# Optimization experiments

Measured on AMD Instinct MI355X. Metric: run time of the kernel, lower is better.

Reference implementation:

```python
"""Hybrid interleaved diffusion / flow-matching backbone over latent tokens with an un-noised context prefix.

Inputs:  x (BATCH, SEQ, D_MODEL) noisy latent tokens on a GRID_W-wide grid; c (BATCH, D_MODEL) conditioning;
         ctx (BATCH, CTX_LEN, D_MODEL) context tokens; c_ctx (D_MODEL,) learned context modulation vector;
         per-layer weights (see setup_inputs).
Output:  (BATCH, SEQ, D_MODEL) latent stream after DEPTH layers and a final RMSNorm.
Layer i uses token mixer (i mod 3): 0 = multi-head latent attention, 1 = windowed GQA with sinks,
2 = 2-D neighbourhood attention; every layer is followed by a squared-ReLU MLP.
"""
import jax, jax.numpy as jnp
from jax import lax

D_MODEL = 1024
BATCH = 8
SEQ = 8192
DEPTH = 4

GRID_W = 64
CTX_LEN = 256
N_MIXERS = 3
N_A_LAYERS = (DEPTH + 2) // 3
N_B_LAYERS = (DEPTH + 1) // 3
N_C_LAYERS = DEPTH // 3

D_FF = 4 * D_MODEL
N_MOD = 6
EPS = 1e-6
ROPE_BASE = 10000.0
Q_BLOCK = 128
NEG_INF = -1e30

MLA_HEADS = 16
MLA_Q_RANK = 256
MLA_KV_RANK = 128
MLA_NOPE = 64
MLA_ROPE = 32
MLA_V = 64

SWA_Q_HEADS = 16
SWA_KV_HEADS = 4
SWA_HEAD_DIM = 64
SWA_WINDOW = 128
SWA_BLOCK = 128

NA_HEADS = 16
NA_HEAD_DIM = 64
NA_ROWS = 8
NA_COLS = 16


def rmsnorm(x, g):
    x32 = x.astype(jnp.float32)
    y = x32 * lax.rsqrt(jnp.mean(x32 * x32, axis=-1, keepdims=True) + EPS)
    return (y * g.astype(jnp.float32)).astype(x.dtype)


def modulate(h, shift, scale):
    return h * (1 + scale) + shift


def axial_rope_angles(n_tokens, rot_dim):
    t = jnp.arange(n_tokens, dtype=jnp.int32)
    row = (t // GRID_W).astype(jnp.float32)
    col = (t % GRID_W).astype(jnp.float32)
    n_freq = rot_dim // 4
    inv_freq = ROPE_BASE ** (-jnp.arange(n_freq, dtype=jnp.float32) / n_freq)
    ang = jnp.concatenate([row[:, None] * inv_freq, col[:, None] * inv_freq], axis=-1)
    return jnp.cos(ang), jnp.sin(ang)


def apply_rope(x, cos, sin):
    x32 = x.astype(jnp.float32).reshape(x.shape[:-1] + (x.shape[-1] // 2, 2))
    x1, x2 = x32[..., 0], x32[..., 1]
    c = cos[None, :, None, :]
    s = sin[None, :, None, :]
    out = jnp.stack([x1 * c - x2 * s, x1 * s + x2 * c], axis=-1)
    return out.reshape(x.shape).astype(x.dtype)


def ctx_attention(q, k, v, scale):
    s = jnp.einsum('bqhd,bkhd->bhqk', q, k, preferred_element_type=jnp.float32) * scale
    p = jax.nn.softmax(s, axis=-1).astype(v.dtype)
    return jnp.einsum('bhqk,bkhd->bqhd', p, v)


def mla_queries(q_lat, qa_g, w_qb, rope):
    b, n, _ = q_lat.shape
    q = (rmsnorm(q_lat, qa_g) @ w_qb).reshape(b, n, MLA_HEADS, MLA_NOPE + MLA_ROPE)
    q_nope, q_pe = q[..., :MLA_NOPE], q[..., MLA_NOPE:]
    if rope is not None:
        q_pe = apply_rope(q_pe, rope[0], rope[1])
    return jnp.concatenate([q_nope, q_pe], axis=-1)


def mla_keys_values(kv_lat, k_pe, kva_g, w_kvb, rope):
    b, n, _ = kv_lat.shape
    kv = (rmsnorm(kv_lat, kva_g) @ w_kvb).reshape(b, n, MLA_HEADS, MLA_NOPE + MLA_V)
    k_nope, v = kv[..., :MLA_NOPE], kv[..., MLA_NOPE:]
    k_pe = k_pe[:, :, None, :]
    if rope is not None:
        k_pe = apply_rope(k_pe, rope[0], rope[1])
    k = jnp.concatenate([k_nope, jnp.broadcast_to(k_pe, k_nope.shape[:-1] + (MLA_ROPE,))], axis=-1)
    return k, v


def mixer_mla(h, hc, w_in, qa_g, w_qb, kva_g, w_kvb, w_o, need_ctx):
    b, n, _ = h.shape
    L = hc.shape[1]
    scale = (MLA_NOPE + MLA_ROPE) ** -0.5
    rope = axial_rope_angles(n, MLA_ROPE)
    q_lat, kv_lat, k_pe = jnp.split(h @ w_in, [MLA_Q_RANK, MLA_Q_RANK + MLA_KV_RANK], axis=-1)
    q = mla_queries(q_lat, qa_g, w_qb, rope)
    k, v = mla_keys_values(kv_lat, k_pe, kva_g, w_kvb, rope)
    if need_ctx:
        qc_lat, kvc_lat, kc_pe = jnp.split(hc @ w_in, [MLA_Q_RANK, MLA_Q_RANK + MLA_KV_RANK], axis=-1)
    else:
        kvc_lat, kc_pe = jnp.split(hc @ w_in[:, MLA_Q_RANK:], [MLA_KV_RANK], axis=-1)
    kc, vc = mla_keys_values(kvc_lat, kc_pe, kva_g, w_kvb, None)
    k_all = jnp.concatenate([kc, k], axis=1)
    v_all = jnp.concatenate([vc, v], axis=1)
    nb = n // Q_BLOCK
    qb = q.reshape(b, nb, Q_BLOCK, MLA_HEADS, MLA_NOPE + MLA_ROPE).transpose(1, 0, 2, 3, 4)

    def block(qi):
        s = jnp.einsum('bqhd,bkhd->bhqk', qi, k_all, preferred_element_type=jnp.float32) * scale
        p = jax.nn.softmax(s, axis=-1).astype(v_all.dtype)
        return jnp.einsum('bhqk,bkhd->bqhd', p, v_all)

    o = lax.map(block, qb)
    y = o.transpose(1, 0, 2, 3, 4).reshape(b, n, MLA_HEADS * MLA_V) @ w_o
    yc = None
    if need_ctx:
        qc = mla_queries(qc_lat, qa_g, w_qb, None)
        yc = ctx_attention(qc, kc, vc, scale).reshape(b, L, MLA_HEADS * MLA_V) @ w_o
    return y, yc


def mixer_swa(h, hc, w_qkv, sink, w_o, need_ctx):
    b, n, _ = h.shape
    L = hc.shape[1]
    grp = SWA_Q_HEADS // SWA_KV_HEADS
    dq = SWA_Q_HEADS * SWA_HEAD_DIM
    dkv = SWA_KV_HEADS * SWA_HEAD_DIM
    scale = SWA_HEAD_DIM ** -0.5
    cos, sin = axial_rope_angles(n, SWA_HEAD_DIM)
    q, k, v = jnp.split(h @ w_qkv, [dq, dq + dkv], axis=-1)
    q = apply_rope(q.reshape(b, n, SWA_Q_HEADS, SWA_HEAD_DIM), cos, sin)
    q = q.reshape(b, n, SWA_KV_HEADS, grp, SWA_HEAD_DIM)
    k = apply_rope(k.reshape(b, n, SWA_KV_HEADS, SWA_HEAD_DIM), cos, sin)
    v = v.reshape(b, n, SWA_KV_HEADS, SWA_HEAD_DIM)
    kc, vc = jnp.split(hc @ w_qkv[:, dq:], [dkv], axis=-1)
    kc = kc.reshape(b, L, SWA_KV_HEADS, SWA_HEAD_DIM)
    vc = vc.reshape(b, L, SWA_KV_HEADS, SWA_HEAD_DIM)
    sink_g = sink.astype(jnp.float32).reshape(SWA_KV_HEADS, grp)
    pad = ((0, 0), (SWA_BLOCK, SWA_BLOCK), (0, 0), (0, 0))
    kp = jnp.pad(k, pad)
    vp = jnp.pad(v, pad)
    n_band = 3 * SWA_BLOCK

    def block(bi):
        start = bi * SWA_BLOCK
        qi = lax.dynamic_slice_in_dim(q, start, SWA_BLOCK, axis=1)
        ki = lax.dynamic_slice_in_dim(kp, start, n_band, axis=1)
        vi = lax.dynamic_slice_in_dim(vp, start, n_band, axis=1)
        qpos = start + jnp.arange(SWA_BLOCK)
        kpos = start - SWA_BLOCK + jnp.arange(n_band)
        valid = (kpos >= 0)[None, :] & (kpos < n)[None, :] & (jnp.abs(qpos[:, None] - kpos[None, :]) <= SWA_WINDOW)
        s_loc = jnp.einsum('bqhgd,bkhd->bhgqk', qi, ki, preferred_element_type=jnp.float32) * scale
        s_loc = jnp.where(valid, s_loc, NEG_INF)
        s_ctx = jnp.einsum('bqhgd,bkhd->bhgqk', qi, kc, preferred_element_type=jnp.float32) * scale
        s_sink = jnp.broadcast_to(sink_g[None, :, :, None, None], s_loc.shape[:-1] + (1,))
        p = jax.nn.softmax(jnp.concatenate([s_loc, s_ctx, s_sink], axis=-1), axis=-1)
        p_loc = p[..., :n_band].astype(v.dtype)
        p_ctx = p[..., n_band:n_band + L].astype(v.dtype)
        return (jnp.einsum('bhgqk,bkhd->bqhgd', p_loc, vi)
                + jnp.einsum('bhgqk,bkhd->bqhgd', p_ctx, vc))

    o = lax.map(block, jnp.arange(n // SWA_BLOCK))
    y = o.transpose(1, 0, 2, 3, 4, 5).reshape(b, n, dq) @ w_o
    yc = None
    if need_ctx:
        qc = (hc @ w_qkv[:, :dq]).reshape(b, L, SWA_KV_HEADS, grp, SWA_HEAD_DIM)
        s = jnp.einsum('bqhgd,bkhd->bhgqk', qc, kc, preferred_element_type=jnp.float32) * scale
        s_sink = jnp.broadcast_to(sink_g[None, :, :, None, None], s.shape[:-1] + (1,))
        p = jax.nn.softmax(jnp.concatenate([s, s_sink], axis=-1), axis=-1)[..., :L].astype(vc.dtype)
        yc = jnp.einsum('bhgqk,bkhd->bqhgd', p, vc).reshape(b, L, dq) @ w_o
    return y, yc


def mixer_na(h, hc, w_qkv, rel_bias, w_o, need_ctx):
    b, n, _ = h.shape
    L = hc.shape[1]
    rows = n // GRID_W
    kh = min(NA_ROWS, rows)
    dm = NA_HEADS * NA_HEAD_DIM
    scale = NA_HEAD_DIM ** -0.5
    q, k, v = jnp.split(h @ w_qkv, [dm, 2 * dm], axis=-1)
    grid = (b, rows, GRID_W, NA_HEADS, NA_HEAD_DIM)
    q, k, v = q.reshape(grid), k.reshape(grid), v.reshape(grid)
    kc, vc = jnp.split(hc @ w_qkv[:, dm:], [dm], axis=-1)
    kc = kc.reshape(b, L, NA_HEADS, NA_HEAD_DIM)
    vc = vc.reshape(b, L, NA_HEADS, NA_HEAD_DIM)
    col = jnp.arange(GRID_W)
    col_start = jnp.clip(col - NA_COLS // 2, 0, GRID_W - NA_COLS)
    col_valid = (col[None, :] >= col_start[:, None]) & (col[None, :] < col_start[:, None] + NA_COLS)
    dc_idx = jnp.clip(col[None, :] - col[:, None] + NA_COLS - 1, 0, 2 * NA_COLS - 2)
    bias_cols = rel_bias.astype(jnp.float32)[:, :, dc_idx]
    bias_cols = jnp.where(col_valid, bias_cols, NEG_INF)

    def row_block(r):
        rs = jnp.clip(r - kh // 2, 0, rows - kh)
        qi = lax.dynamic_index_in_dim(q, r, axis=1, keepdims=False)
        ki = lax.dynamic_slice_in_dim(k, rs, kh, axis=1)
        vi = lax.dynamic_slice_in_dim(v, rs, kh, axis=1)
        dr_idx = rs + jnp.arange(kh) - r + NA_ROWS - 1
        bias = jnp.take(bias_cols, dr_idx, axis=1).transpose(0, 2, 1, 3)
        s_loc = jnp.einsum('bqhd,bjkhd->bhqjk', qi, ki, preferred_element_type=jnp.float32) * scale + bias[None]
        s_loc = s_loc.reshape(b, NA_HEADS, GRID_W, kh * GRID_W)
        s_ctx = jnp.einsum('bqhd,blhd->bhql', qi, kc, preferred_element_type=jnp.float32) * scale
        p = jax.nn.softmax(jnp.concatenate([s_loc, s_ctx], axis=-1), axis=-1)
        p_loc = p[..., :kh * GRID_W].reshape(b, NA_HEADS, GRID_W, kh, GRID_W).astype(v.dtype)
        p_ctx = p[..., kh * GRID_W:].astype(v.dtype)
        return (jnp.einsum('bhqjk,bjkhd->bqhd', p_loc, vi)
                + jnp.einsum('bhql,blhd->bqhd', p_ctx, vc))

    o = lax.map(row_block, jnp.arange(rows))
    y = o.transpose(1, 0, 2, 3, 4).reshape(b, n, dm) @ w_o
    yc = None
    if need_ctx:
        qc = (hc @ w_qkv[:, :dm]).reshape(b, L, NA_HEADS, NA_HEAD_DIM)
        yc = ctx_attention(qc, kc, vc, scale).reshape(b, L, dm) @ w_o
    return y, yc


def sq_relu_mlp(h, w1, w2):
    return jnp.square(jax.nn.relu(h @ w1)) @ w2


def setup_inputs(seed: int = 0) -> dict:
    key = jax.random.key(seed)
    ks = jax.random.split(key, 24)

    def w(k, shape, fan_in, gain=1.0):
        return jax.random.normal(k, shape, jnp.float32) * (gain * fan_in ** -0.5)

    def gn(k, shape):
        return 1.0 + 0.05 * jax.random.normal(k, shape, jnp.float32)

    D = D_MODEL
    return {
        'x': jax.random.normal(ks[0], (BATCH, SEQ, D), jnp.float32),
        'c': jax.random.normal(ks[1], (BATCH, D), jnp.float32),
        'ctx': jax.random.normal(ks[2], (BATCH, CTX_LEN, D), jnp.float32),
        'c_ctx': jax.random.normal(ks[3], (D,), jnp.float32),
        'ada_w': w(ks[4], (DEPTH, D, N_MOD * D), D, 0.5),
        'ada_b': 0.02 * jax.random.normal(ks[5], (DEPTH, N_MOD * D), jnp.float32),
        'norm_mix_g': gn(ks[6], (DEPTH, D)),
        'norm_mlp_g': gn(ks[7], (DEPTH, D)),
        'norm_out_g': gn(ks[8], (D,)),
        'mlp_w1': w(ks[9], (DEPTH, D, D_FF), D),
        'mlp_w2': w(ks[10], (DEPTH, D_FF, D), D_FF),
        'mla_w_in': w(ks[11], (N_A_LAYERS, D, MLA_Q_RANK + MLA_KV_RANK + MLA_ROPE), D),
        'mla_qa_g': gn(ks[12], (N_A_LAYERS, MLA_Q_RANK)),
        'mla_w_qb': w(ks[13], (N_A_LAYERS, MLA_Q_RANK, MLA_HEADS * (MLA_NOPE + MLA_ROPE)), MLA_Q_RANK),
        'mla_kva_g': gn(ks[14], (N_A_LAYERS, MLA_KV_RANK)),
        'mla_w_kvb': w(ks[15], (N_A_LAYERS, MLA_KV_RANK, MLA_HEADS * (MLA_NOPE + MLA_V)), MLA_KV_RANK),
        'mla_w_o': w(ks[16], (N_A_LAYERS, MLA_HEADS * MLA_V, D), MLA_HEADS * MLA_V),
        'swa_w_qkv': w(ks[17], (N_B_LAYERS, D, (SWA_Q_HEADS + 2 * SWA_KV_HEADS) * SWA_HEAD_DIM), D),
        'swa_sink': 0.5 * jax.random.normal(ks[18], (N_B_LAYERS, SWA_Q_HEADS), jnp.float32),
        'swa_w_o': w(ks[19], (N_B_LAYERS, SWA_Q_HEADS * SWA_HEAD_DIM, D), SWA_Q_HEADS * SWA_HEAD_DIM),
        'na_w_qkv': w(ks[20], (N_C_LAYERS, D, 3 * NA_HEADS * NA_HEAD_DIM), D),
        'na_rel_bias': 0.5 * jax.random.normal(ks[21], (N_C_LAYERS, NA_HEADS, 2 * NA_ROWS - 1, 2 * NA_COLS - 1), jnp.float32),
        'na_w_o': w(ks[22], (N_C_LAYERS, NA_HEADS * NA_HEAD_DIM, D), NA_HEADS * NA_HEAD_DIM),
    }


def reference(x, c, ctx, c_ctx, ada_w, ada_b, norm_mix_g, norm_mlp_g, norm_out_g, mlp_w1, mlp_w2,
              mla_w_in, mla_qa_g, mla_w_qb, mla_kva_g, mla_w_kvb, mla_w_o,
              swa_w_qkv, swa_sink, swa_w_o, na_w_qkv, na_rel_bias, na_w_o):
    D = D_MODEL
    c_act = jax.nn.silu(c)
    cc_act = jax.nn.silu(c_ctx)
    for i in range(DEPTH):
        need_ctx = i < DEPTH - 1
        mod = c_act @ ada_w[i] + ada_b[i]
        sh1, sc1, g1, sh2, sc2, g2 = jnp.split(mod[:, None, :], N_MOD, axis=-1)
        n_mod_c = N_MOD if need_ctx else 3
        mod_c = cc_act @ ada_w[i][:, :n_mod_c * D] + ada_b[i][:n_mod_c * D]
        mods_c = jnp.split(mod_c, n_mod_c, axis=-1)
        h = modulate(rmsnorm(x, norm_mix_g[i]), sh1, sc1)
        hc = modulate(rmsnorm(ctx, norm_mix_g[i]), mods_c[0], mods_c[1])
        kind, j = i % N_MIXERS, i // N_MIXERS
        if kind == 0:
            y, yc = mixer_mla(h, hc, mla_w_in[j], mla_qa_g[j], mla_w_qb[j], mla_kva_g[j], mla_w_kvb[j], mla_w_o[j], need_ctx)
        elif kind == 1:
            y, yc = mixer_swa(h, hc, swa_w_qkv[j], swa_sink[j], swa_w_o[j], need_ctx)
        else:
            y, yc = mixer_na(h, hc, na_w_qkv[j], na_rel_bias[j], na_w_o[j], need_ctx)
        x = x + g1 * y
        x = x + g2 * sq_relu_mlp(modulate(rmsnorm(x, norm_mlp_g[i]), sh2, sc2), mlp_w1[i], mlp_w2[i])
        if need_ctx:
            ctx = ctx + mods_c[2] * yc
            hc2 = modulate(rmsnorm(ctx, norm_mlp_g[i]), mods_c[3], mods_c[4])
            ctx = ctx + mods_c[5] * sq_relu_mlp(hc2, mlp_w1[i], mlp_w2[i])
    return rmsnorm(x, norm_out_g)
```

## Files before the change

kernel.hip:

```cpp
#include <hip/hip_runtime.h>
#include <hip/hip_cooperative_groups.h>
#include <cstdio>
#include <cstdint>
namespace cg = cooperative_groups;

#define LAS __attribute__((address_space(3)))
typedef unsigned short bf16_t;
typedef short bf16x8 __attribute__((ext_vector_type(8)));
typedef float f32x4 __attribute__((ext_vector_type(4)));
typedef float f32x16 __attribute__((ext_vector_type(16)));
typedef unsigned u32x4 __attribute__((ext_vector_type(4)));
typedef unsigned u32x2 __attribute__((ext_vector_type(2)));

constexpr int NB = 8, SEQ = 8192, DM = 1024, CTX = 256, FF = 4096;
constexpr int ML = NB * SEQ;
constexpr int MC = NB * CTX;
constexpr int MT = ML + MC;
constexpr int KVLEN = CTX + SEQ;
constexpr float EPS = 1e-6f;
constexpr float LOG2E = 1.4426950408889634f;

__device__ __forceinline__ unsigned cvtpk(float lo, float hi) {
    typedef float f2 __attribute__((ext_vector_type(2))); typedef __bf16 b2 __attribute__((ext_vector_type(2)));
    f2 v = {lo, hi}; b2 b = __builtin_convertvector(v, b2); return __builtin_bit_cast(unsigned, b);
}
__device__ __forceinline__ int lane_id() { int l; asm volatile("v_mbcnt_lo_u32_b32 %0, -1, 0\n\tv_mbcnt_hi_u32_b32 %0, -1, %0" : "=v"(l)); return l; }
__device__ __forceinline__ float shfl_xor_l(float v, int mask, int lane) { return __int_as_float(__builtin_amdgcn_ds_bpermute((lane ^ mask) << 2, __float_as_int(v))); }
__device__ __forceinline__ int perm16(int x) { return 8 * ((x >> 2) & 1) + (x & 3) + 4 * (x >> 3); }

namespace pg8 {
constexpr int BM = 256, BK = 64, HALF = 128, HTB = HALF * BK * 2, STAGE_BYTES = 8 * HTB, NXCD = 8, WGM = 8;
__host__ __device__ __forceinline__ int lds_byte(int r, int c) { const int st = (r >> 4) * 2 + (c >> 5), rr = r & 15, cc = c & 31, ob = rr * 64 + cc * 2; return st * 1024 + (ob ^ (((ob >> 9) & 1) << 5)); }
__host__ __device__ __forceinline__ void stage_rc(int b, int& R, int& C) { const int st = b / 1024, sb = b % 1024, swz = sb ^ (((sb >> 9) & 1) << 5); R = (st >> 1) * 16 + swz / 64; C = (st & 1) * 32 + (swz % 64) / 2; }
__host__ __device__ __forceinline__ int perm32(int rho) { const int n = rho >> 4, i = rho & 15; return 8 * (i >> 2) + 4 * n + (i & 3); }

struct Unit { int pm, pn; };
struct Gemm { const bf16_t* A; const bf16_t* Bt; int M, N, K, lda, ldb; };

struct StaticOrder {
    int nM, nN, nwg, G, c;
    __device__ void init(int M, int N, int G_, int c_) { nM = M / BM; nN = N / BM; nwg = nM * nN; G = G_; c = c_; }
    __device__ bool next(int i, Unit& u) const {
        const long L = (long)i * G + c; if (L >= nwg) return false;
        int wgid = (int)L; { const int q = nwg / NXCD, r = nwg % NXCD, xcd = wgid % NXCD, off = wgid / NXCD; wgid = (xcd < r ? xcd * (q + 1) : r * (q + 1) + (xcd - r) * q) + off; }
        const int nig = WGM * nN, gid = wgid / nig, fm = gid * WGM, gsz = (nM - fm) < WGM ? (nM - fm) : WGM;
        u.pm = fm + ((wgid % nig) % gsz); u.pn = (wgid % nig) / gsz; return true;
    }
};

template <class Epi, class Sched, bool ALIGN_EPI>
__device__ __forceinline__ void gemm_phase(LAS unsigned char* lds, const Gemm g, const Sched& S, const Epi& E, int wave_s) {
    int tid_l = wave_s * 64 + lane_id(); asm volatile("" : "+v"(tid_l));
    const int tid = tid_l, wid = __builtin_amdgcn_readfirstlane(tid >> 6), lane = tid & 63, wr = wid >> 2, wc = wid & 3, fr = lane & 15, fq = lane >> 4;
    const int K = g.K, nt = K / BK;
    unsigned voffA[2], voffB[2];
#pragma unroll
    for (int i = 0; i < 2; ++i) { int R, C; stage_rc(tid * 16 + i * 8192, R, C); const int Rb = Epi::PERM ? ((R & ~31) + perm32(R & 31)) : R;
        voffA[i] = (unsigned)(R * g.lda + C) * 2u; voffB[i] = (unsigned)(Rb * g.ldb + C) * 2u; }
    const size_t kstep = (size_t)(BK * 2);
    const size_t hstepA = (size_t)HALF * g.lda * 2, hstepB = (size_t)HALF * g.ldb * 2;
    const size_t tstepA = 2 * hstepA, tstepB = 2 * hstepB;
    const unsigned ldsw = (unsigned)wid * 1024u;
    const int aoff = lds_byte(wr * 64 + fr, fq * 8), boff = lds_byte(wc * 32 + fr, fq * 8);
#define PG8_SA(b, h) (((b) * 2 + (h)) * HTB)
#define PG8_SB(b, h) ((4 + (b) * 2 + (h)) * HTB)
#define PG8_STAGE(bufoff, gbase, voff) do { _Pragma("unroll") for (int _i = 0; _i < 2; ++_i) \
        __builtin_amdgcn_global_load_lds((const unsigned*)((const char*)(gbase) + (voff)[_i]), (LAS unsigned*)(lds + (bufoff) + ldsw + _i * 8192), 16, 0, 0); } while (0)
#define PG8_LDA(dst, b, h) do { _Pragma("unroll") for (int m = 0; m < 4; ++m) _Pragma("unroll") for (int k = 0; k < 2; ++k) dst[m][k] = *(const LAS bf16x8*)(lds + PG8_SA(b, h) + aoff + m * 2048 + k * 1024); } while (0)
#define PG8_LDB(dst, b, h) do { _Pragma("unroll") for (int n = 0; n < 2; ++n) _Pragma("unroll") for (int k = 0; k < 2; ++k) dst[n][k] = *(const LAS bf16x8*)(lds + PG8_SB(b, h) + boff + n * 2048 + k * 1024); } while (0)
#define PG8_MMA(ai, bj, At, Bt) do { __builtin_amdgcn_s_setprio(1); _Pragma("unroll") for (int m = 0; m < 4; ++m) _Pragma("unroll") for (int n = 0; n < 2; ++n) _Pragma("unroll") for (int k = 0; k < 2; ++k) \
        acc[ai][bj][m][n] = __builtin_amdgcn_mfma_f32_16x16x32_bf16(Bt[n][k], At[m][k], acc[ai][bj][m][n], 0, 0, 0); __builtin_amdgcn_s_setprio(0); } while (0)
#define PG8_WAIT_V(n) asm volatile("s_waitcnt vmcnt(" #n ")" ::: "memory")
#define PG8_WAIT_L(n) asm volatile("s_waitcnt lgkmcnt(" #n ")" ::: "memory")
#define PG8_BAR __builtin_amdgcn_s_barrier()
#define PG8_SCHED __builtin_amdgcn_sched_barrier(0)
    Unit cur, nxt; int ui = 0;
    if (!S.next(0, cur)) return;
    f32x4 acc[2][2][4][2];
#pragma unroll
    for (int a = 0; a < 2; ++a)
#pragma unroll
        for (int b = 0; b < 2; ++b)
#pragma unroll
            for (int m = 0; m < 4; ++m)
#pragma unroll
                for (int n = 0; n < 2; ++n) acc[a][b][m][n] = (f32x4){0.f, 0.f, 0.f, 0.f};
    bf16x8 At[4][2], B0[2][2], B1[2][2];
    const char* cA = (const char*)g.A + (size_t)cur.pm * tstepA; const char* cB = (const char*)g.Bt + (size_t)cur.pn * tstepB;
    PG8_STAGE(PG8_SB(0, 0), cB, voffB); PG8_STAGE(PG8_SB(0, 1), cB + hstepB, voffB); PG8_STAGE(PG8_SA(0, 0), cA, voffA); PG8_STAGE(PG8_SA(0, 1), cA + hstepA, voffA);
    if (wr == 1) PG8_BAR;
    PG8_WAIT_V(2); PG8_BAR;
    PG8_STAGE(PG8_SB(1, 0), cB + kstep, voffB); PG8_STAGE(PG8_SA(1, 0), cA + kstep, voffA); PG8_STAGE(PG8_SB(1, 1), cB + hstepB + kstep, voffB);
    PG8_WAIT_V(6); PG8_BAR;
    for (;;) {
        const bool has_next = S.next(ui + 1, nxt);
        const char* nA = has_next ? (const char*)g.A + (size_t)nxt.pm * tstepA : cA; const char* nB = has_next ? (const char*)g.Bt + (size_t)nxt.pn * tstepB : cB;
        for (int t = 0; t < nt; t += 2) {
            const bool last = (t == nt - 2);
            const char* a1 = cA + (size_t)(t + 1) * kstep;
            const char* a2 = last ? nA : cA + (size_t)(t + 2) * kstep; const char* b2 = last ? nB : cB + (size_t)(t + 2) * kstep;
            const char* a3 = a2 + kstep; const char* b3 = b2 + kstep;
            PG8_LDB(B0, 0, 0); PG8_LDB(B1, 0, 1); PG8_SCHED; PG8_LDA(At, 0, 0); PG8_STAGE(PG8_SA(1, 1), a1 + hstepA, voffA);
            PG8_WAIT_V(8); PG8_WAIT_L(0); PG8_BAR; PG8_MMA(0, 0, At, B0); PG8_MMA(0, 1, At, B1); PG8_BAR; PG8_SCHED;
            PG8_LDA(At, 0, 1); PG8_STAGE(PG8_SB(0, 0), b2, voffB); PG8_STAGE(PG8_SB(0, 1), b2 + hstepB, voffB); PG8_STAGE(PG8_SA(0, 0), a2, voffA);
            PG8_WAIT_V(8); PG8_WAIT_L(0); PG8_BAR; PG8_MMA(1, 0, At, B0); PG8_MMA(1, 1, At, B1); PG8_BAR; PG8_SCHED;
            PG8_LDB(B0, 1, 0); PG8_LDB(B1, 1, 1); PG8_SCHED; PG8_LDA(At, 1, 0); PG8_STAGE(PG8_SA(0, 1), a2 + hstepA, voffA);
            PG8_WAIT_V(8); PG8_WAIT_L(0); PG8_BAR; PG8_MMA(0, 0, At, B0); PG8_MMA(0, 1, At, B1); PG8_BAR; PG8_SCHED;
            PG8_LDA(At, 1, 1); PG8_STAGE(PG8_SB(1, 0), b3, voffB); PG8_STAGE(PG8_SB(1, 1), b3 + hstepB, voffB); PG8_STAGE(PG8_SA(1, 0), a3, voffA);
            PG8_WAIT_V(8); PG8_WAIT_L(0); PG8_BAR; PG8_MMA(1, 0, At, B0); PG8_MMA(1, 1, At, B1); PG8_BAR; PG8_SCHED;
        }
        if constexpr (ALIGN_EPI) { if (wr == 0) PG8_BAR; }
        E(acc, cur, wr, wc, fr, fq);
        if (!has_next) break;
#pragma unroll
        for (int a = 0; a < 2; ++a)
#pragma unroll
            for (int b = 0; b < 2; ++b)
#pragma unroll
                for (int m = 0; m < 4; ++m)
#pragma unroll
                    for (int n = 0; n < 2; ++n) acc[a][b][m][n] = (f32x4){0.f, 0.f, 0.f, 0.f};
        cur = nxt; cA = nA; cB = nB; ++ui;
        if constexpr (ALIGN_EPI) { if (wr == 1) PG8_BAR; }
    }
    PG8_WAIT_V(0);
    if constexpr (!ALIGN_EPI) { if (wr == 0) PG8_BAR; }
    PG8_BAR;
#undef PG8_SA
#undef PG8_SB
#undef PG8_STAGE
#undef PG8_LDA
#undef PG8_LDB
#undef PG8_MMA
#undef PG8_WAIT_V
#undef PG8_WAIT_L
#undef PG8_BAR
#undef PG8_SCHED
}
}

typedef const f32x4 (&AccRef)[2][2][4][2];

__device__ __forceinline__ void rope8(float (&v)[8], const float* tab) {
    const f32x4 t0 = *(const f32x4*)tab, t1 = *(const f32x4*)(tab + 4);
    float x1, x2;
    x1 = v[0]; x2 = v[1]; v[0] = x1 * t0[0] - x2 * t0[1]; v[1] = x1 * t0[1] + x2 * t0[0];
    x1 = v[2]; x2 = v[3]; v[2] = x1 * t0[2] - x2 * t0[3]; v[3] = x1 * t0[3] + x2 * t0[2];
    x1 = v[4]; x2 = v[5]; v[4] = x1 * t1[0] - x2 * t1[1]; v[5] = x1 * t1[1] + x2 * t1[0];
    x1 = v[6]; x2 = v[7]; v[6] = x1 * t1[2] - x2 * t1[3]; v[7] = x1 * t1[3] + x2 * t1[2];
}
__device__ __forceinline__ u32x4 pack8(const float (&v)[8]) { u32x4 w; w.x = cvtpk(v[0], v[1]); w.y = cvtpk(v[2], v[3]); w.z = cvtpk(v[4], v[5]); w.w = cvtpk(v[6], v[7]); return w; }

template <int MODE> struct EpiProj {
    static constexpr bool PERM = true;
    bf16_t* Q; bf16_t* K; bf16_t* VT; const float* rope; const float* ssq; float qscale;
    __device__ __forceinline__ void operator()(AccRef acc, const pg8::Unit& u, int wr, int wc, int fr_, int fq_) const {
        int lane_e = lane_id(); asm volatile("" : "+v"(lane_e)); const int fr = lane_e & 15, fq = lane_e >> 4; (void)fr_; (void)fq_;
        constexpr int LDQ = (MODE == 0) ? 1536 : 1024, NQ = (MODE == 0) ? 1536 : (MODE == 1 ? 0 : 1024);
        constexpr int LDK = (MODE == 2) ? 256 : 1024, NK = LDK, VCOLS = LDK;
#pragma unroll
        for (int ai = 0; ai < 2; ++ai)
#pragma unroll
            for (int m = 0; m < 4; ++m) {
                const int row = u.pm * 256 + ai * 128 + wr * 64 + m * 16 + fr;
                const bool isctx = row >= ML; const int rc = row - ML;
                const int b = isctx ? (rc >> 8) : (row >> 13);
                const int tok = row & 8191;
                const int kpos = isctx ? (rc & 255) : 256 + tok;
                const size_t kvrow = (size_t)b * KVLEN + kpos;
                const int vpos = (kpos & ~15) | perm16(kpos & 15);
                float rs = 1.f; if (MODE <= 1) rs = rsqrtf(ssq[row] * (MODE == 0 ? 1.f / 256.f : 1.f / 128.f) + EPS);
#pragma unroll
                for (int bj = 0; bj < 2; ++bj) {
                    const int col = u.pn * 256 + bj * 128 + wc * 32 + 8 * fq;
                    float v[8];
#pragma unroll
                    for (int j = 0; j < 4; ++j) { v[j] = acc[ai][bj][m][0][j] * rs; v[4 + j] = acc[ai][bj][m][1][j] * rs; }
                    if (MODE == 2) { if (!isctx && col < 1280) rope8(v, rope + ((size_t)tok * 32 + ((col & 63) >> 1)) * 2); }
                    if (MODE == 0) { const int c96 = col % 96; if (!isctx && c96 >= 64) rope8(v, rope + ((size_t)tok * 16 + ((c96 - 64) >> 1)) * 2); }
                    bool isv; int kc;
                    if (MODE == 1) { const int within = col & 127; isv = within >= 64; kc = (col >> 7) * 64 + (within & 63); }
                    else { isv = col >= NQ + NK; kc = isv ? col - NQ - NK : col - NQ; }
                    if (MODE != 1 && col < NQ) {
#pragma unroll
                        for (int j = 0; j < 8; ++j) v[j] *= qscale;
                        *(u32x4*)(Q + (size_t)row * LDQ + col) = pack8(v);
                    } else if (MODE != 0 && !isv) {
                        *(u32x4*)(K + kvrow * LDK + kc) = pack8(v);
                    } else if (MODE != 0) {
                        bf16_t* vp = VT + ((size_t)(b * VCOLS + kc)) * KVLEN + vpos;
#pragma unroll
                        for (int j = 0; j < 8; ++j) vp[(size_t)j * KVLEN] = (bf16_t)(cvtpk(v[j], 0.f) & 0xffffu);
                    }
                }
            }
    }
};

struct EpiLat {
    static constexpr bool PERM = true;
    bf16_t* lat; float* ssq_q; float* ssq_kv; bf16_t* KPE; const float* rope;
    __device__ __forceinline__ void operator()(AccRef acc, const pg8::Unit& u, int wr, int wc, int fr_, int fq_) const {
        int lane_e = lane_id(); asm volatile("" : "+v"(lane_e)); const int fr = lane_e & 15, fq = lane_e >> 4; (void)fr_; (void)fq_;
#pragma unroll
        for (int ai = 0; ai < 2; ++ai)
#pragma unroll
            for (int m = 0; m < 4; ++m) {
                const int row = u.pm * 256 + ai * 128 + wr * 64 + m * 16 + fr;
                const bool isctx = row >= ML; const int rc = row - ML;
                const int b = isctx ? (rc >> 8) : (row >> 13);
                const int tok = row & 8191;
                const int kpos = isctx ? (rc & 255) : 256 + tok;
                const size_t kvrow = (size_t)b * KVLEN + kpos;
                float ss = 0.f;
#pragma unroll
                for (int bj = 0; bj < 2; ++bj) {
                    const int col = u.pn * 256 + bj * 128 + wc * 32 + 8 * fq;
                    float v[8];
#pragma unroll
                    for (int j = 0; j < 4; ++j) { v[j] = acc[ai][bj][m][0][j]; v[4 + j] = acc[ai][bj][m][1][j]; }
                    if (col < 384) {
#pragma unroll
                        for (int j = 0; j < 8; ++j) ss += v[j] * v[j];
                        *(u32x4*)(lat + (size_t)row * 512 + col) = pack8(v);
                    } else if (col < 416) {
                        if (!isctx) rope8(v, rope + ((size_t)tok * 16 + ((col - 384) >> 1)) * 2);
                        *(u32x4*)(KPE + kvrow * 32 + (col - 384)) = pack8(v);
                    }
                }
                ss += shfl_xor_l(ss, 16, lane_e); ss += shfl_xor_l(ss, 32, lane_e);
                if (fq == 0 && (u.pn == 0 || wc < 4)) unsafeAtomicAdd((u.pn == 0 ? ssq_q : ssq_kv) + row, ss);
            }
    }
};

struct EpiResid {
    static constexpr bool PERM = false;
    const float* xin_l; const float* xin_c; float* xout_l; float* xout_c; const float* gate;
    __device__ __forceinline__ void operator()(AccRef acc, const pg8::Unit& u, int wr, int wc, int fr_, int fq_) const {
        int lane_e = lane_id(); asm volatile("" : "+v"(lane_e)); const int fr = lane_e & 15, fq = lane_e >> 4; (void)fr_; (void)fq_;
#pragma unroll
        for (int ai = 0; ai < 2; ++ai)
#pragma unroll
            for (int m = 0; m < 4; ++m) {
                const int row = u.pm * 256 + ai * 128 + wr * 64 + m * 16 + fr;
                const bool isctx = row >= ML;
                const float* xi = isctx ? xin_c + (size_t)(row - ML) * DM : xin_l + (size_t)row * DM;
                float* xo = isctx ? xout_c + (size_t)(row - ML) * DM : xout_l + (size_t)row * DM;
                const float* gp = gate + (isctx ? 8 : (row >> 13)) * 6144;
#pragma unroll
                for (int bj = 0; bj < 2; ++bj)
#pragma unroll
                    for (int n = 0; n < 2; ++n) {
                        const int col = u.pn * 256 + bj * 128 + wc * 32 + 16 * n + 4 * fq;
                        const f32x4 x = *(const f32x4*)(xi + col), gv = *(const f32x4*)(gp + col);
                        *(f32x4*)(xo + col) = x + gv * acc[ai][bj][m][n];
                    }
            }
    }
};

struct EpiSqRelu {
    static constexpr bool PERM = true;
    bf16_t* O; int ldc;
    __device__ __forceinline__ void operator()(AccRef acc, const pg8::Unit& u, int wr, int wc, int fr_, int fq_) const {
        int lane_e = lane_id(); asm volatile("" : "+v"(lane_e)); const int fr = lane_e & 15, fq = lane_e >> 4; (void)fr_; (void)fq_;
#pragma unroll
        for (int ai = 0; ai < 2; ++ai)
#pragma unroll
            for (int m = 0; m < 4; ++m) {
                const int row = u.pm * 256 + ai * 128 + wr * 64 + m * 16 + fr;
#pragma unroll
                for (int bj = 0; bj < 2; ++bj) {
                    const int col = u.pn * 256 + bj * 128 + wc * 32 + 8 * fq;
                    float v[8];
#pragma unroll
                    for (int j = 0; j < 4; ++j) { float a = fmaxf(acc[ai][bj][m][0][j], 0.f), c = fmaxf(acc[ai][bj][m][1][j], 0.f); v[j] = a * a; v[4 + j] = c * c; }
                    *(u32x4*)(O + (size_t)row * ldc + col) = pack8(v);
                }
            }
    }
};

constexpr int KP = 208, VP = 144;
constexpr int KT_BYTES = 64 * KP, VT_BYTES = 64 * VP, ABUF = KT_BYTES + VT_BYTES;
constexpr int ATT_BIAS_OFF = 2 * ABUF;
struct AttnP { const bf16_t* Q; const bf16_t* K; const bf16_t* KPE; const bf16_t* VT; bf16_t* O; const float* sink; const float* bias; int nunits; };

template <int VAR>
__device__ __forceinline__ void attn_phase(LAS unsigned char* lds, const AttnP P, int vcu, int G, int wave_s) {
    constexpr int ND0 = (VAR == 0) ? 6 : 4;
    constexpr int QPITCH = (VAR == 0) ? 1536 : 1024, QH = (VAR == 0) ? 96 : 64;
    constexpr int KPITCH = (VAR == 1) ? 256 : 1024, VCOLS = (VAR == 1) ? 256 : 1024;
    int tid_l = wave_s * 64 + lane_id(); asm volatile("" : "+v"(tid_l));
    const int tid = tid_l, lane = tid & 63, r32 = lane & 31, hi = lane >> 5;
    const int w = __builtin_amdgcn_readfirstlane(tid >> 6);
    LAS float* bias_lds = (LAS float*)(lds + ATT_BIAS_OFF);
    for (int it = 0;; ++it) {
        int u;
        if (VAR == 0 && G == 256) { u = (it < 16) ? ((it * 8 + (vcu >> 5)) * 32 + (vcu & 31)) : (4096 + (it - 16) * 256 + vcu); }
        else u = it * G + vcu;
        if (u >= P.nunits) break;
        const bool isctx = u >= 4096;
        int b, hq, hk, qrow, nt; int p_a = 0, p_b = 0;
        if (VAR == 0) {
            if (!isctx) { const int bh = u >> 5, qb = u & 31; b = bh >> 4; hq = bh & 15; qrow = b * SEQ + qb * 256 + 32 * w; nt = 132; }
            else { const int cu = u - 4096; b = cu >> 4; hq = cu & 15; qrow = ML + b * 256 + 32 * w; nt = 4; }
            hk = hq;
        } else if (VAR == 1) {
            if (!isctx) { const int blk = u & 63, hp = (u >> 6) & 7; b = u >> 9; hq = 2 * hp + (w >> 2); hk = hp >> 1; qrow = b * SEQ + blk * 128 + 32 * (w & 3);
                          const int jlo = blk == 0 ? 2 : 0, jhi = blk == 63 ? 4 : 6; nt = 4 + jhi - jlo; p_a = blk * 128 - 128 + 64 * jlo;   p_b = blk * 128 + 32 * (w & 3);   }
            else { const int cu = u - 4096, half = cu & 1, hp = (cu >> 1) & 7; b = cu >> 4; hq = 2 * hp + (w >> 2); hk = hp >> 1; qrow = ML + b * 256 + half * 128 + 32 * (w & 3); nt = 4; }
        } else {
            if (!isctx) { const int rq = u & 31; hq = (u >> 5) & 15; b = u >> 9; const int r0 = 4 * rq; qrow = b * SEQ + (r0 + (w >> 1)) * 64 + 32 * (w & 1);
                          int lo = r0 - 4; lo = lo < 0 ? 0 : (lo > 120 ? 120 : lo); int h2 = r0 - 1; h2 = h2 < 0 ? 0 : (h2 > 120 ? 120 : h2); nt = 4 + (h2 + 8 - lo); p_a = lo;   p_b = r0 + (w >> 1);   }
            else { const int cu = u - 4096; b = cu >> 4; hq = cu & 15; qrow = ML + b * 256 + 32 * w; nt = 4; }
            hk = hq;
        }
        if (VAR == 2 && !isctx) { if (tid < 465) bias_lds[tid] = P.bias[hq * 465 + tid] * LOG2E; }
        bf16x8 qf[ND0];
        { const bf16_t* qp = P.Q + (size_t)(qrow + r32) * QPITCH + hq * QH + hi * 8;
#pragma unroll
          for (int d0 = 0; d0 < ND0; ++d0) qf[d0] = *(const bf16x8*)(qp + d0 * 16); }
        float mrun = -1e30f, lrun = 0.f;
        if (VAR == 1) { mrun = P.sink[hq] * LOG2E; lrun = (hi == 0) ? 1.f : 0.f; }
        f32x16 o0 = {}, o1 = {};
        const bf16_t* kbase = P.K + ((size_t)b * KVLEN + (tid >> 3)) * KPITCH + hk * 64 + (tid & 7) * 8;
        const bf16_t* pebase = P.KPE + ((size_t)b * KVLEN + (tid >> 2)) * 32 + (tid & 3) * 8;
        const bf16_t* vbase = P.VT + ((size_t)(b * VCOLS + hk * 64 + (tid >> 3))) * KVLEN + (tid & 7) * 8;
        u32x4 kreg, pereg = {}, vreg;
#define TILE_KPOS(t) ((t) < 4 ? 64 * (t) : (VAR == 0 ? 64 * (t) : (VAR == 1 ? 256 + p_a + 64 * ((t) - 4) : 256 + 64 * (p_a + (t) - 4))))
#define TILE_LOAD(t) do { const int kp_ = TILE_KPOS(t); kreg = *(const u32x4*)(kbase + (size_t)kp_ * KPITCH); \
        if (VAR == 0 && tid < 256) pereg = *(const u32x4*)(pebase + (size_t)kp_ * 32); vreg = *(const u32x4*)(vbase + kp_); } while (0)
#define TILE_STORE(buf) do { LAS unsigned char* kb_ = lds + (buf) * ABUF; *(LAS u32x4*)(kb_ + (tid >> 3) * KP + (tid & 7) * 16) = kreg; \
        if (VAR == 0 && tid < 256) *(LAS u32x4*)(kb_ + (tid >> 2) * KP + 128 + (tid & 3) * 16) = pereg; \
        *(LAS u32x4*)(kb_ + KT_BYTES + (tid >> 3) * VP + (tid & 7) * 16) = vreg; } while (0)
        TILE_LOAD(0); TILE_STORE(0); __syncthreads();
        for (int t = 0; t < nt; ++t) {
            if (t + 1 < nt) TILE_LOAD(t + 1);
            bool need = true;
            if (VAR == 1 && t >= 4) { const int lp = p_a + 64 * (t - 4); need = (lp + 63 >= p_b - 128) && (lp <= p_b + 31 + 128); }
            if (VAR == 2 && t >= 4) { const int kr = p_a + t - 4; int rs = p_b - 4; rs = rs < 0 ? 0 : (rs > 120 ? 120 : rs); need = (kr >= rs) && (kr < rs + 8); }
            if (need) {
                const LAS unsigned char* kt = lds + (t & 1) * ABUF; const LAS unsigned char* vt = kt + KT_BYTES;
                f32x16 p0 = {}, p1 = {};
#pragma unroll
                for (int d0 = 0; d0 < ND0; ++d0) {
                    const bf16x8 k0 = *(const LAS bf16x8*)(kt + r32 * KP + d0 * 32 + hi * 16);
                    const bf16x8 k1 = *(const LAS bf16x8*)(kt + (32 + r32) * KP + d0 * 32 + hi * 16);
                    p0 = __builtin_amdgcn_mfma_f32_32x32x16_bf16(k0, qf[d0], p0, 0, 0, 0);
                    p1 = __builtin_amdgcn_mfma_f32_32x32x16_bf16(k1, qf[d0], p1, 0, 0, 0);
                }
                if (VAR == 1 && t >= 4) {
                    const int d0_ = p_a + 64 * (t - 4) - (p_b + r32) + 4 * hi + 128;
#pragma unroll
                    for (int r = 0; r < 16; ++r) { const int dd = d0_ + (r & 3) + 8 * (r >> 2);
                        if ((unsigned)dd > 256u) p0[r] = -1e30f; if ((unsigned)(dd + 32) > 256u) p1[r] = -1e30f; }
                }
                if (VAR == 2 && t >= 4) {
                    const int kr = p_a + t - 4, c = (qrow & 63) + r32; int cs = c - 8; cs = cs < 0 ? 0 : (cs > 48 ? 48 : cs);
                    const LAS float* brow = bias_lds + (kr - p_b + 7) * 31;
#pragma unroll
                    for (int r = 0; r < 16; ++r) { const int kc = 4 * hi + (r & 3) + 8 * (r >> 2);
                        { int bi = kc - c + 15; bi = bi < 0 ? 0 : (bi > 30 ? 30 : bi); p0[r] = ((unsigned)(kc - cs) < 16u) ? p0[r] + brow[bi] : -1e30f; }
                        { int bi = kc + 32 - c + 15; bi = bi < 0 ? 0 : (bi > 30 ? 30 : bi); p1[r] = ((unsigned)(kc + 32 - cs) < 16u) ? p1[r] + brow[bi] : -1e30f; } }
                }
                float rm = fmaxf(p0[0], p1[0]);
#pragma unroll
                for (int r = 1; r < 16; ++r) rm = fmaxf(rm, fmaxf(p0[r], p1[r]));
                rm = fmaxf(rm, shfl_xor_l(rm, 32, lane));
                const float mn = fmaxf(mrun, rm), f = __builtin_amdgcn_exp2f(mrun - mn); mrun = mn;
                float sum = 0.f;
#pragma unroll
                for (int r = 0; r < 16; ++r) { p0[r] = __builtin_amdgcn_exp2f(p0[r] - mn); p1[r] = __builtin_amdgcn_exp2f(p1[r] - mn); sum += p0[r] + p1[r]; }
                lrun = lrun * f + sum;
#pragma unroll
                for (int r = 0; r < 16; ++r) { o0[r] *= f; o1[r] *= f; }
                bf16x8 pk[4];
                { u32x4 a; a.x = cvtpk(p0[0], p0[1]); a.y = cvtpk(p0[2], p0[3]); a.z = cvtpk(p0[4], p0[5]); a.w = cvtpk(p0[6], p0[7]); pk[0] = __builtin_bit_cast(bf16x8, a); }
                { u32x4 a; a.x = cvtpk(p0[8], p0[9]); a.y = cvtpk(p0[10], p0[11]); a.z = cvtpk(p0[12], p0[13]); a.w = cvtpk(p0[14], p0[15]); pk[1] = __builtin_bit_cast(bf16x8, a); }
                { u32x4 a; a.x = cvtpk(p1[0], p1[1]); a.y = cvtpk(p1[2], p1[3]); a.z = cvtpk(p1[4], p1[5]); a.w = cvtpk(p1[6], p1[7]); pk[2] = __builtin_bit_cast(bf16x8, a); }
                { u32x4 a; a.x = cvtpk(p1[8], p1[9]); a.y = cvtpk(p1[10], p1[11]); a.z = cvtpk(p1[12], p1[13]); a.w = cvtpk(p1[14], p1[15]); pk[3] = __builtin_bit_cast(bf16x8, a); }
#pragma unroll
                for (int kk = 0; kk < 4; ++kk) {
                    const bf16x8 v0 = *(const LAS bf16x8*)(vt + r32 * VP + kk * 32 + hi * 16);
                    const bf16x8 v1 = *(const LAS bf16x8*)(vt + (32 + r32) * VP + kk * 32 + hi * 16);
                    o0 = __builtin_amdgcn_mfma_f32_32x32x16_bf16(v0, pk[kk], o0, 0, 0, 0);
                    o1 = __builtin_amdgcn_mfma_f32_32x32x16_bf16(v1, pk[kk], o1, 0, 0, 0);
                }
            }
            if (t + 1 < nt) TILE_STORE((t + 1) & 1);
            __syncthreads();
        }
#undef TILE_KPOS
#undef TILE_LOAD
#undef TILE_STORE
        const float lt = lrun + shfl_xor_l(lrun, 32, lane), inv = 1.f / lt;
        bf16_t* op = P.O + (size_t)(qrow + r32) * DM + hq * 64 + 4 * hi;
#pragma unroll
        for (int g = 0; g < 4; ++g) {
            u32x2 a; a.x = cvtpk(o0[4 * g] * inv, o0[4 * g + 1] * inv); a.y = cvtpk(o0[4 * g + 2] * inv, o0[4 * g + 3] * inv); *(u32x2*)(op + 8 * g) = a;
            u32x2 c; c.x = cvtpk(o1[4 * g] * inv, o1[4 * g + 1] * inv); c.y = cvtpk(o1[4 * g + 2] * inv, o1[4 * g + 3] * inv); *(u32x2*)(op + 32 + 8 * g) = c;
        }
    }
}

constexpr size_t MiB = 1u << 20;
constexpr size_t WS_MOD = 0, WS_SSQ = 1 * MiB, WS_ROPE16 = 3 * MiB, WS_ROPE32 = 4 * MiB, WS_KPE = 6 * MiB, WS_XC = 12 * MiB;
constexpr size_t WS_W1T = 20 * MiB, WS_W2T = 52 * MiB, WS_MLA = 84 * MiB  , WS_SWA = 94 * MiB  , WS_NA = 99 * MiB  ;
constexpr size_t WS_H = 108 * MiB, WS_Q = 240 * MiB, WS_K = 438 * MiB, WS_VT = 570 * MiB, WS_O = 702 * MiB, WS_LAT = 702 * MiB, WS_HID = 240 * MiB, WS_END = 834 * MiB;

__device__ __forceinline__ float wave_sum(float v, int lane) {
#pragma unroll
    for (int o = 1; o < 64; o <<= 1) v += shfl_xor_l(v, o, lane);
    return v;
}
__device__ __forceinline__ void sincos_red(float x, float& sn, float& cs) {
    const float n = rintf(x * 0.15915494309189535f);
    float r = fmaf(-n, 6.2831854820251465f, x); r = fmaf(-n, -1.7484555e-7f, r);
    const float rev = r * 0.15915494309189535f;
    sn = __builtin_amdgcn_sinf(rev); cs = __builtin_amdgcn_cosf(rev);
}
__device__ __forceinline__ void transpose_item(const float* W, int K, int N, bf16_t* WT, const float* g, LAS float* scr, int item, int lane) {
    const int nblk = N / 32, kb = item / nblk, nb = item % nblk, k0 = 64 * kb, n0 = 32 * nb;
#pragma unroll 8
    for (int i = 0; i < 32; ++i) { const int kk = 2 * i + (lane >> 5); float v = W[(size_t)(k0 + kk) * N + n0 + (lane & 31)]; if (g) v *= g[k0 + kk]; scr[kk * 33 + (lane & 31)] = v; }
    asm volatile("s_waitcnt lgkmcnt(0)" ::: "memory");
    const int c = lane & 7;
#pragma unroll
    for (int j = 0; j < 4; ++j) { const int n = (lane >> 3) + 8 * j; const LAS float* s = scr + (8 * c) * 33 + n;
        u32x4 o; o.x = cvtpk(s[0 * 33], s[1 * 33]); o.y = cvtpk(s[2 * 33], s[3 * 33]); o.z = cvtpk(s[4 * 33], s[5 * 33]); o.w = cvtpk(s[6 * 33], s[7 * 33]);
        *(u32x4*)(WT + (size_t)(n0 + n) * K + k0 + 8 * c) = o; }
    asm volatile("s_waitcnt lgkmcnt(0)" ::: "memory");
}

struct Args { const float* in[23]; float* out; unsigned char* ws; };

__device__ __forceinline__ void norm_pass(const float* xl, const float* xc, const float* g, const float* mod, int sh_off, int sc_off, bf16_t* H, int Mrows, int gw, int NGW) {
    int lane = lane_id(); asm volatile("" : "+v"(lane));
    for (int row = gw; row < Mrows; row += NGW) {
        const bool isctx = row >= ML;
        const float* xr = isctx ? xc + (size_t)(row - ML) * DM : xl + (size_t)row * DM;
        const float* mp = mod + (isctx ? 8 : (row >> 13)) * 6144;
        f32x4 v[4]; float ss = 0.f;
#pragma unroll
        for (int j = 0; j < 4; ++j) { v[j] = *(const f32x4*)(xr + 4 * lane + 256 * j); ss += (v[j][0] * v[j][0] + v[j][1] * v[j][1]) + (v[j][2] * v[j][2] + v[j][3] * v[j][3]); }
        const float rstd = rsqrtf(wave_sum(ss, lane) * (1.f / DM) + EPS);
#pragma unroll
        for (int j = 0; j < 4; ++j) { const int col = 4 * lane + 256 * j;
            const f32x4 gg = *(const f32x4*)(g + col), sh = *(const f32x4*)(mp + sh_off + col), sc = *(const f32x4*)(mp + sc_off + col);
            const f32x4 y = v[j] * rstd * gg * (sc + 1.f) + sh;
            u32x2 o; o.x = cvtpk(y[0], y[1]); o.y = cvtpk(y[2], y[3]); *(u32x2*)(H + (size_t)row * DM + col) = o; }
    }
}

__global__ void __launch_bounds__(512, 2) fwd_megakernel(Args a) {
    extern __shared__ __attribute__((aligned(16))) unsigned char lds_raw[];
    LAS unsigned char* lds = (LAS unsigned char*)lds_raw;
    cg::grid_group grid = cg::this_grid();
    const int wave = __builtin_amdgcn_readfirstlane((int)threadIdx.x >> 6);
    const int G = gridDim.x, bid = blockIdx.x;
    const int vcu = (G % 8 == 0) ? (bid % 8) * (G / 8) + bid / 8 : bid;
    const int gw = vcu * 8 + wave, NGW = G * 8;
    unsigned char* ws = a.ws;
    const float* x_in = a.in[0]; const float* c_in = a.in[1]; const float* ctx_in = a.in[2]; const float* cctx_in = a.in[3];
    const float* ada_w = a.in[4]; const float* ada_b = a.in[5]; const float* norm_mix_g = a.in[6]; const float* norm_mlp_g = a.in[7]; const float* norm_out_g = a.in[8];
    float* MOD = (float*)(ws + WS_MOD); float* SSQ = (float*)(ws + WS_SSQ);
    float* ROPE16 = (float*)(ws + WS_ROPE16); float* ROPE32 = (float*)(ws + WS_ROPE32);
    bf16_t* KPE = (bf16_t*)(ws + WS_KPE); float* XC = (float*)(ws + WS_XC);
    bf16_t* H = (bf16_t*)(ws + WS_H); bf16_t* Qb = (bf16_t*)(ws + WS_Q); bf16_t* Kb = (bf16_t*)(ws + WS_K); bf16_t* VTb = (bf16_t*)(ws + WS_VT);
    bf16_t* Ob = (bf16_t*)(ws + WS_O); bf16_t* LAT = (bf16_t*)(ws + WS_LAT); bf16_t* HID = (bf16_t*)(ws + WS_HID);
    float* X = a.out;

    {
        const int lane = lane_id(), tid = wave * 64 + lane;
        LAS float* act = (LAS float*)(lds + 65536); LAS float* red = (LAS float*)(lds + 102400);
        for (int i = tid; i < 9 * 1024; i += 512) { const int b = i >> 10, k = i & 1023; const float v = b < 8 ? c_in[b * 1024 + k] : cctx_in[k]; act[i] = v / (1.f + __builtin_amdgcn_exp2f(-v * LOG2E)); }
        __syncthreads();
        for (int it = bid; it < 384; it += G) {
            const int layer = it / 96, n0 = (it % 96) * 64;
            const float* W = ada_w + (size_t)layer * 1024 * 6144 + n0 + lane;
            float s0 = 0, s1 = 0, s2 = 0, s3 = 0, s4 = 0, s5 = 0, s6 = 0, s7 = 0, s8 = 0;
#pragma unroll 8
            for (int k = wave * 128; k < wave * 128 + 128; ++k) { const float wv = W[(size_t)k * 6144];
                s0 += act[k] * wv; s1 += act[1024 + k] * wv; s2 += act[2048 + k] * wv; s3 += act[3072 + k] * wv; s4 += act[4096 + k] * wv;
                s5 += act[5120 + k] * wv; s6 += act[6144 + k] * wv; s7 += act[7168 + k] * wv; s8 += act[8192 + k] * wv; }
            LAS float* rp = red + wave * 576 + lane;
            rp[0] = s0; rp[64] = s1; rp[128] = s2; rp[192] = s3; rp[256] = s4; rp[320] = s5; rp[384] = s6; rp[448] = s7; rp[512] = s8;
            __syncthreads();
            for (int i = tid; i < 576; i += 512) { float s = 0.f;
#pragma unroll
                for (int ww = 0; ww < 8; ++ww) s += red[ww * 576 + i];
                const int b = i >> 6, l = i & 63; MOD[((size_t)layer * 9 + b) * 6144 + n0 + l] = s + ada_b[layer * 6144 + n0 + l]; }
            __syncthreads();
        }
        __syncthreads();
        LAS float* scr = (LAS float*)(lds + wave * 16384);
        int base = 0;
#define TR(Wsrc, K_, N_, dst, gsc) do { const int n_ = ((K_) / 64) * ((N_) / 32); \
            for (int it_ = (gw + NGW - (base % NGW)) % NGW; it_ < n_; it_ += NGW) transpose_item((Wsrc), (K_), (N_), (dst), (gsc), scr, it_, lane); base += n_; } while (0)
        for (int L = 0; L < 4; ++L) {
            TR(a.in[9] + (size_t)L * DM * FF, DM, FF, (bf16_t*)(ws + WS_W1T + (size_t)L * 8 * MiB), (const float*)nullptr);
            TR(a.in[10] + (size_t)L * FF * DM, FF, DM, (bf16_t*)(ws + WS_W2T + (size_t)L * 8 * MiB), (const float*)nullptr);
        }
        for (int j = 0; j < 2; ++j) {
            unsigned char* mb = ws + WS_MLA + (size_t)j * 5 * MiB;
            TR(a.in[11] + (size_t)j * DM * 416, DM, 416, (bf16_t*)mb, (const float*)nullptr);
            TR(a.in[13] + (size_t)j * 256 * 1536, 256, 1536, (bf16_t*)(mb + 1 * MiB), a.in[12] + j * 256);
            TR(a.in[15] + (size_t)j * 128 * 2048, 128, 2048, (bf16_t*)(mb + 1 * MiB + 768 * 1024), a.in[14] + j * 128);
            TR(a.in[16] + (size_t)j * DM * DM, DM, DM, (bf16_t*)(mb + 3 * MiB), (const float*)nullptr);
            u32x4* z = (u32x4*)(mb + (size_t)416 * 1024 * 2);
            for (int i = gw * 64 + lane; i < 96 * 1024 * 2 / 16; i += NGW * 64) z[i] = (u32x4){0u, 0u, 0u, 0u};
        }
        TR(a.in[17], DM, 1536, (bf16_t*)(ws + WS_SWA), (const float*)nullptr);
        TR(a.in[19], DM, DM, (bf16_t*)(ws + WS_SWA + 3 * MiB), (const float*)nullptr);
        TR(a.in[20], DM, 3072, (bf16_t*)(ws + WS_NA), (const float*)nullptr);
        TR(a.in[22], DM, DM, (bf16_t*)(ws + WS_NA + 6 * MiB), (const float*)nullptr);
#undef TR
        for (int i = gw * 64 + lane; i < 8192 * 16; i += NGW * 64) { const int t = i >> 4, p = i & 15; const int f = p & 7; const float pos = (float)(p < 8 ? (t >> 6) : (t & 63));
            const float ang = pos * __builtin_amdgcn_exp2f(-(float)f * (13.287712379549449f / 8.f)); float sn, cs; sincos_red(ang, sn, cs); ROPE16[2 * i] = cs; ROPE16[2 * i + 1] = sn; }
        for (int i = gw * 64 + lane; i < 8192 * 32; i += NGW * 64) { const int t = i >> 5, p = i & 31; const int f = p & 15; const float pos = (float)(p < 16 ? (t >> 6) : (t & 63));
            const float ang = pos * __builtin_amdgcn_exp2f(-(float)f * (13.287712379549449f / 16.f)); float sn, cs; sincos_red(ang, sn, cs); ROPE32[2 * i] = cs; ROPE32[2 * i + 1] = sn; }
        for (int i = gw * 64 + lane; i < 4 * MT; i += NGW * 64) SSQ[i] = 0.f;
    }
    grid.sync();

    for (int L = 0; L < 4; ++L) {
        const int kind = L % 3, jl = L / 3; const bool last = (L == 3);
        const float* modL = MOD + (size_t)L * 9 * 6144;
        const float* xl = (L == 0) ? x_in : X; const float* xc = (L == 0) ? ctx_in : XC;
        norm_pass(xl, xc, norm_mix_g + L * DM, modL, 0, 1024, H, MT, gw, NGW);
        grid.sync();
        if (kind == 0) {
            unsigned char* mb = ws + WS_MLA + (size_t)jl * 5 * MiB;
            float* ssq_q = SSQ + (size_t)jl * 2 * MT; float* ssq_kv = ssq_q + MT;
            {
                pg8::Gemm g{H, (const bf16_t*)mb, MT, 512, DM, DM, DM}; pg8::StaticOrder S; S.init(MT, 512, G, bid);
                EpiLat E{LAT, ssq_q, ssq_kv, KPE, ROPE16};
                pg8::gemm_phase<EpiLat, pg8::StaticOrder, true>(lds, g, S, E, wave);
            }
            grid.sync();
            {
                pg8::Gemm g{LAT, (const bf16_t*)(mb + 1 * MiB), MT, 1536, 256, 512, 256}; pg8::StaticOrder S; S.init(MT, 1536, G, bid);
                EpiProj<0> E{Qb, nullptr, nullptr, ROPE16, ssq_q, 0.10206207261596577f * LOG2E};
                pg8::gemm_phase<EpiProj<0>, pg8::StaticOrder, true>(lds, g, S, E, wave);
            }
            {
                pg8::Gemm g{LAT + 256, (const bf16_t*)(mb + 1 * MiB + 768 * 1024), MT, 2048, 128, 512, 128}; pg8::StaticOrder S; S.init(MT, 2048, G, bid);
                EpiProj<1> E{nullptr, Kb, VTb, nullptr, ssq_kv, 1.f};
                pg8::gemm_phase<EpiProj<1>, pg8::StaticOrder, true>(lds, g, S, E, wave);
            }
        } else if (kind == 1) {
            pg8::Gemm g{H, (const bf16_t*)(ws + WS_SWA), MT, 1536, DM, DM, DM}; pg8::StaticOrder S; S.init(MT, 1536, G, bid);
            EpiProj<2> E{Qb, Kb, VTb, ROPE32, nullptr, 0.125f * LOG2E};
            pg8::gemm_phase<EpiProj<2>, pg8::StaticOrder, true>(lds, g, S, E, wave);
        } else {
            pg8::Gemm g{H, (const bf16_t*)(ws + WS_NA), MT, 3072, DM, DM, DM}; pg8::StaticOrder S; S.init(MT, 3072, G, bid);
            EpiProj<3> E{Qb, Kb, VTb, nullptr, nullptr, 0.125f * LOG2E};
            pg8::gemm_phase<EpiProj<3>, pg8::StaticOrder, true>(lds, g, S, E, wave);
        }
        grid.sync();
        {
            AttnP P{Qb, Kb, KPE, VTb, Ob, a.in[18], a.in[21], last ? 4096 : 4096 + 128};
            if (kind == 0) attn_phase<0>(lds, P, vcu, G, wave);
            else if (kind == 1) attn_phase<1>(lds, P, vcu, G, wave);
            else attn_phase<2>(lds, P, vcu, G, wave);
        }
        grid.sync();
        const int Mres = last ? ML : MT;
        {
            const bf16_t* wo = (const bf16_t*)(kind == 0 ? ws + WS_MLA + (size_t)jl * 5 * MiB + 3 * MiB : (kind == 1 ? ws + WS_SWA + 3 * MiB : ws + WS_NA + 6 * MiB));
            pg8::Gemm g{Ob, wo, Mres, DM, DM, DM, DM}; pg8::StaticOrder S; S.init(Mres, DM, G, bid);
            EpiResid E{xl, xc, X, XC, modL + 2048};
            pg8::gemm_phase<EpiResid, pg8::StaticOrder, true>(lds, g, S, E, wave);
        }
        grid.sync();
        norm_pass(X, XC, norm_mlp_g + L * DM, modL, 3072, 4096, H, Mres, gw, NGW);
        grid.sync();
        {
            pg8::Gemm g{H, (const bf16_t*)(ws + WS_W1T + (size_t)L * 8 * MiB), Mres, FF, DM, DM, DM}; pg8::StaticOrder S; S.init(Mres, FF, G, bid);
            EpiSqRelu E{HID, FF};
            pg8::gemm_phase<EpiSqRelu, pg8::StaticOrder, true>(lds, g, S, E, wave);
        }
        grid.sync();
        {
            pg8::Gemm g{HID, (const bf16_t*)(ws + WS_W2T + (size_t)L * 8 * MiB), Mres, DM, FF, FF, FF}; pg8::StaticOrder S; S.init(Mres, DM, G, bid);
            EpiResid E{X, XC, X, XC, modL + 5120};
            pg8::gemm_phase<EpiResid, pg8::StaticOrder, true>(lds, g, S, E, wave);
        }
        grid.sync();
    }
    int lane = lane_id(); asm volatile("" : "+v"(lane));
    for (int row = gw; row < ML; row += NGW) {
        float* xr = X + (size_t)row * DM;
        f32x4 v[4]; float ss = 0.f;
#pragma unroll
        for (int j = 0; j < 4; ++j) { v[j] = *(const f32x4*)(xr + 4 * lane + 256 * j); ss += (v[j][0] * v[j][0] + v[j][1] * v[j][1]) + (v[j][2] * v[j][2] + v[j][3] * v[j][3]); }
        const float rstd = rsqrtf(wave_sum(ss, lane) * (1.f / DM) + EPS);
#pragma unroll
        for (int j = 0; j < 4; ++j) { const int col = 4 * lane + 256 * j; const f32x4 gg = *(const f32x4*)(norm_out_g + col); *(f32x4*)(xr + col) = v[j] * rstd * gg; }
    }
}

constexpr int LDS_BYTES = 147456;
extern "C" void kernel_launch(void* const* d_in, const int* in_sizes, int n_in, void* d_out, int out_size, void* d_ws, size_t ws_size, hipStream_t stream) {
    static int grid = 0;
    if (grid == 0) {
        if (n_in != 23 || out_size != ML * DM || ws_size < WS_END) { fprintf(stderr, "kernel_launch: unexpected shapes (n_in %d out %d ws %zu)\n", n_in, out_size, ws_size); grid = -1; return; }
        int dev = 0, cus = 0, per_cu = 0;
        hipGetDevice(&dev); hipDeviceGetAttribute(&cus, hipDeviceAttributeMultiprocessorCount, dev);
        if (hipFuncSetAttribute((const void*)fwd_megakernel, hipFuncAttributeMaxDynamicSharedMemorySize, LDS_BYTES) != hipSuccess) { fprintf(stderr, "kernel_launch: hipFuncSetAttribute failed\n"); grid = -1; return; }
        if (hipOccupancyMaxActiveBlocksPerMultiprocessor(&per_cu, (const void*)fwd_megakernel, 512, LDS_BYTES) != hipSuccess || per_cu < 1) { fprintf(stderr, "kernel_launch: occupancy query gave %d\n", per_cu); per_cu = 1; }
        (void)hipGetLastError();
        grid = cus * per_cu;
    }
    if (grid < 0) return;
    Args a{};
    for (int i = 0; i < 23; ++i) a.in[i] = (const float*)d_in[i];
    a.out = (float*)d_out; a.ws = (unsigned char*)d_ws;
    void* args[] = {&a};
    hipError_t e = hipLaunchCooperativeKernel((const void*)fwd_megakernel, dim3(grid), dim3(512), args, LDS_BYTES, stream);
    if (e != hipSuccess) fprintf(stderr, "cooperative launch failed: %s (grid %d)\n", hipGetErrorString(e), grid);
}
```

Before: 16.59 ms.

## Fold RMSNorm and modulation into GEMM epilogues, add XCD barrier, rework attention softmax

The standalone norm passes are removed. The next norm's scale-and-shift is applied in the residual epilogue, which writes bf16 activations and accumulates per-row sums of squares. The weight-folded shift is precomputed as a per-batch bias (nbias) and added in the consumer GEMM epilogues after rsqrt scaling. Cooperative grid.sync is replaced by a custom XCD-aware barrier whose counters are cleared by a memset before each launch. The attention loop gets a lazy-rescale online softmax with a reference max, split K/V prefetch and tile rotation for MLA. Together these drop two grid-wide passes and barriers per layer. The cost is more epilogue work, atomics and numeric approximation from rescale thresholds.

```diff
diff --git a/kernel.hip b/kernel.hip
--- a/kernel.hip
+++ b/kernel.hip
@@ -153,7 +153,7 @@
 
 template <int MODE> struct EpiProj {
     static constexpr bool PERM = true;
-    bf16_t* Q; bf16_t* K; bf16_t* VT; const float* rope; const float* ssq; float qscale;
+    bf16_t* Q; bf16_t* K; bf16_t* VT; const float* rope; const float* ssq; float qscale; const float* nbias;
     __device__ __forceinline__ void operator()(AccRef acc, const pg8::Unit& u, int wr, int wc, int fr_, int fq_) const {
         int lane_e = lane_id(); asm volatile("" : "+v"(lane_e)); const int fr = lane_e & 15, fq = lane_e >> 4; (void)fr_; (void)fq_;
         constexpr int LDQ = (MODE == 0) ? 1536 : 1024, NQ = (MODE == 0) ? 1536 : (MODE == 1 ? 0 : 1024);
@@ -169,13 +169,17 @@
                 const int kpos = isctx ? (rc & 255) : 256 + tok;
                 const size_t kvrow = (size_t)b * KVLEN + kpos;
                 const int vpos = (kpos & ~15) | perm16(kpos & 15);
-                float rs = 1.f; if (MODE <= 1) rs = rsqrtf(ssq[row] * (MODE == 0 ? 1.f / 256.f : 1.f / 128.f) + EPS);
+                const float rs = rsqrtf(ssq[row] * (MODE == 0 ? 1.f / 256.f : (MODE == 1 ? 1.f / 128.f : 1.f / 1024.f)) + EPS);
+                const float* nb = nbias + (isctx ? 8 : b) * 4096;
 #pragma unroll
                 for (int bj = 0; bj < 2; ++bj) {
                     const int col = u.pn * 256 + bj * 128 + wc * 32 + 8 * fq;
                     float v[8];
 #pragma unroll
                     for (int j = 0; j < 4; ++j) { v[j] = acc[ai][bj][m][0][j] * rs; v[4 + j] = acc[ai][bj][m][1][j] * rs; }
+                    if (MODE >= 2) { const f32x4 b0 = *(const f32x4*)(nb + col), b1 = *(const f32x4*)(nb + col + 4);
+#pragma unroll
+                        for (int j = 0; j < 4; ++j) { v[j] += b0[j]; v[4 + j] += b1[j]; } }
                     if (MODE == 2) { if (!isctx && col < 1280) rope8(v, rope + ((size_t)tok * 32 + ((col & 63) >> 1)) * 2); }
                     if (MODE == 0) { const int c96 = col % 96; if (!isctx && c96 >= 64) rope8(v, rope + ((size_t)tok * 16 + ((c96 - 64) >> 1)) * 2); }
                     bool isv; int kc;
@@ -199,7 +203,7 @@
 
 struct EpiLat {
     static constexpr bool PERM = true;
-    bf16_t* lat; float* ssq_q; float* ssq_kv; bf16_t* KPE; const float* rope;
+    bf16_t* lat; float* ssq_q; float* ssq_kv; bf16_t* KPE; const float* rope; const float* ssqn; const float* nbias;
     __device__ __forceinline__ void operator()(AccRef acc, const pg8::Unit& u, int wr, int wc, int fr_, int fq_) const {
         int lane_e = lane_id(); asm volatile("" : "+v"(lane_e)); const int fr = lane_e & 15, fq = lane_e >> 4; (void)fr_; (void)fq_;
 #pragma unroll
@@ -212,13 +216,17 @@
                 const int tok = row & 8191;
                 const int kpos = isctx ? (rc & 255) : 256 + tok;
                 const size_t kvrow = (size_t)b * KVLEN + kpos;
+                const float rs = rsqrtf(ssqn[row] * (1.f / 1024.f) + EPS); const float* nb = nbias + (isctx ? 8 : b) * 4096;
                 float ss = 0.f;
 #pragma unroll
                 for (int bj = 0; bj < 2; ++bj) {
                     const int col = u.pn * 256 + bj * 128 + wc * 32 + 8 * fq;
                     float v[8];
 #pragma unroll
-                    for (int j = 0; j < 4; ++j) { v[j] = acc[ai][bj][m][0][j]; v[4 + j] = acc[ai][bj][m][1][j]; }
+                    for (int j = 0; j < 4; ++j) { v[j] = acc[ai][bj][m][0][j] * rs; v[4 + j] = acc[ai][bj][m][1][j] * rs; }
+                    { const f32x4 b0 = *(const f32x4*)(nb + col), b1 = *(const f32x4*)(nb + col + 4);
+#pragma unroll
+                      for (int j = 0; j < 4; ++j) { v[j] += b0[j]; v[4 + j] += b1[j]; } }
                     if (col < 384) {
 #pragma unroll
                         for (int j = 0; j < 8; ++j) ss += v[j] * v[j];
@@ -237,6 +245,7 @@
 struct EpiResid {
     static constexpr bool PERM = false;
     const float* xin_l; const float* xin_c; float* xout_l; float* xout_c; const float* gate;
+    bf16_t* xa; const float* gn; const float* scn; float* ssqn;
     __device__ __forceinline__ void operator()(AccRef acc, const pg8::Unit& u, int wr, int wc, int fr_, int fq_) const {
         int lane_e = lane_id(); asm volatile("" : "+v"(lane_e)); const int fr = lane_e & 15, fq = lane_e >> 4; (void)fr_; (void)fq_;
 #pragma unroll
@@ -247,22 +256,29 @@
                 const bool isctx = row >= ML;
                 const float* xi = isctx ? xin_c + (size_t)(row - ML) * DM : xin_l + (size_t)row * DM;
                 float* xo = isctx ? xout_c + (size_t)(row - ML) * DM : xout_l + (size_t)row * DM;
-                const float* gp = gate + (isctx ? 8 : (row >> 13)) * 6144;
+                const int bsel = isctx ? 8 : (row >> 13);
+                const float* gp = gate + bsel * 6144;
+                float ss = 0.f;
 #pragma unroll
                 for (int bj = 0; bj < 2; ++bj)
 #pragma unroll
                     for (int n = 0; n < 2; ++n) {
                         const int col = u.pn * 256 + bj * 128 + wc * 32 + 16 * n + 4 * fq;
                         const f32x4 x = *(const f32x4*)(xi + col), gv = *(const f32x4*)(gp + col);
-                        *(f32x4*)(xo + col) = x + gv * acc[ai][bj][m][n];
+                        const f32x4 y = x + gv * acc[ai][bj][m][n];
+                        *(f32x4*)(xo + col) = y;
+                        if (xa) { const f32x4 g4 = *(const f32x4*)(gn + col), s4 = *(const f32x4*)(scn + bsel * 6144 + col); const f32x4 z = y * g4 * (s4 + 1.f);
+                            ss += (y[0] * y[0] + y[1] * y[1]) + (y[2] * y[2] + y[3] * y[3]);
+                            u32x2 o; o.x = cvtpk(z[0], z[1]); o.y = cvtpk(z[2], z[3]); *(u32x2*)(xa + (size_t)row * DM + col) = o; }
                     }
+                if (xa) { ss += shfl_xor_l(ss, 16, lane_e); ss += shfl_xor_l(ss, 32, lane_e); if (fq == 0) unsafeAtomicAdd(ssqn + row, ss); }
             }
     }
 };
 
 struct EpiSqRelu {
     static constexpr bool PERM = true;
-    bf16_t* O; int ldc;
+    bf16_t* O; int ldc; const float* ssqn; const float* nbias;
     __device__ __forceinline__ void operator()(AccRef acc, const pg8::Unit& u, int wr, int wc, int fr_, int fq_) const {
         int lane_e = lane_id(); asm volatile("" : "+v"(lane_e)); const int fr = lane_e & 15, fq = lane_e >> 4; (void)fr_; (void)fq_;
 #pragma unroll
@@ -270,12 +286,14 @@
 #pragma unroll
             for (int m = 0; m < 4; ++m) {
                 const int row = u.pm * 256 + ai * 128 + wr * 64 + m * 16 + fr;
+                const float rs = rsqrtf(ssqn[row] * (1.f / 1024.f) + EPS); const float* nb = nbias + (row >= ML ? 8 : (row >> 13)) * 4096;
 #pragma unroll
                 for (int bj = 0; bj < 2; ++bj) {
                     const int col = u.pn * 256 + bj * 128 + wc * 32 + 8 * fq;
+                    const f32x4 b0 = *(const f32x4*)(nb + col), b1 = *(const f32x4*)(nb + col + 4);
                     float v[8];
 #pragma unroll
-                    for (int j = 0; j < 4; ++j) { float a = fmaxf(acc[ai][bj][m][0][j], 0.f), c = fmaxf(acc[ai][bj][m][1][j], 0.f); v[j] = a * a; v[4 + j] = c * c; }
+                    for (int j = 0; j < 4; ++j) { float a = fmaxf(acc[ai][bj][m][0][j] * rs + b0[j], 0.f), c = fmaxf(acc[ai][bj][m][1][j] * rs + b1[j], 0.f); v[j] = a * a; v[4 + j] = c * c; }
                     *(u32x4*)(O + (size_t)row * ldc + col) = pack8(v);
                 }
             }
@@ -286,12 +304,23 @@
 constexpr int KT_BYTES = 64 * KP, VT_BYTES = 64 * VP, ABUF = KT_BYTES + VT_BYTES;
 constexpr int ATT_BIAS_OFF = 2 * ABUF;
 struct AttnP { const bf16_t* Q; const bf16_t* K; const bf16_t* KPE; const bf16_t* VT; bf16_t* O; const float* sink; const float* bias; int nunits; };
+
+__device__ __forceinline__ float rowmax32(const f32x16& a, const f32x16& b) {
+    float x = __builtin_fmaxf(__builtin_fmaxf(a[0], a[1]), b[0]), y = __builtin_fmaxf(__builtin_fmaxf(a[2], a[3]), b[1]); x = __builtin_fmaxf(__builtin_fmaxf(x, b[2]), b[3]);
+#pragma unroll
+    for (int r = 4; r < 16; r += 4) { x = __builtin_fmaxf(__builtin_fmaxf(x, a[r]), a[r + 1]); y = __builtin_fmaxf(__builtin_fmaxf(y, a[r + 2]), a[r + 3]); x = __builtin_fmaxf(__builtin_fmaxf(x, b[r]), b[r + 1]); y = __builtin_fmaxf(__builtin_fmaxf(y, b[r + 2]), b[r + 3]); }
+    const float m = __builtin_fmaxf(x, y);
+    auto rr = __builtin_amdgcn_permlane32_swap(__float_as_uint(m), __float_as_uint(m), false, false);
+    return __builtin_fmaxf(__uint_as_float(rr[0]), __uint_as_float(rr[1]));
+}
 
 template <int VAR>
 __device__ __forceinline__ void attn_phase(LAS unsigned char* lds, const AttnP P, int vcu, int G, int wave_s) {
     constexpr int ND0 = (VAR == 0) ? 6 : 4;
     constexpr int QPITCH = (VAR == 0) ? 1536 : 1024, QH = (VAR == 0) ? 96 : 64;
     constexpr int KPITCH = (VAR == 1) ? 256 : 1024, VCOLS = (VAR == 1) ? 256 : 1024;
+    constexpr bool USE_NEGM = (VAR != 2);
+    constexpr float THR = 8.f;
     int tid_l = wave_s * 64 + lane_id(); asm volatile("" : "+v"(tid_l));
     const int tid = tid_l, lane = tid & 63, r32 = lane & 31, hi = lane >> 5;
     const int w = __builtin_amdgcn_readfirstlane(tid >> 6);
@@ -309,11 +338,11 @@
             hk = hq;
         } else if (VAR == 1) {
             if (!isctx) { const int blk = u & 63, hp = (u >> 6) & 7; b = u >> 9; hq = 2 * hp + (w >> 2); hk = hp >> 1; qrow = b * SEQ + blk * 128 + 32 * (w & 3);
-                          const int jlo = blk == 0 ? 2 : 0, jhi = blk == 63 ? 4 : 6; nt = 4 + jhi - jlo; p_a = blk * 128 - 128 + 64 * jlo;   p_b = blk * 128 + 32 * (w & 3);   }
+                          const int jlo = blk == 0 ? 2 : 0, jhi = blk == 63 ? 4 : 6; nt = 4 + jhi - jlo; p_a = blk * 128 - 128 + 64 * jlo; p_b = blk * 128 + 32 * (w & 3); }
             else { const int cu = u - 4096, half = cu & 1, hp = (cu >> 1) & 7; b = cu >> 4; hq = 2 * hp + (w >> 2); hk = hp >> 1; qrow = ML + b * 256 + half * 128 + 32 * (w & 3); nt = 4; }
         } else {
             if (!isctx) { const int rq = u & 31; hq = (u >> 5) & 15; b = u >> 9; const int r0 = 4 * rq; qrow = b * SEQ + (r0 + (w >> 1)) * 64 + 32 * (w & 1);
-                          int lo = r0 - 4; lo = lo < 0 ? 0 : (lo > 120 ? 120 : lo); int h2 = r0 - 1; h2 = h2 < 0 ? 0 : (h2 > 120 ? 120 : h2); nt = 4 + (h2 + 8 - lo); p_a = lo;   p_b = r0 + (w >> 1);   }
+                          int lo = r0 - 4; lo = lo < 0 ? 0 : (lo > 120 ? 120 : lo); int h2 = r0 - 1; h2 = h2 < 0 ? 0 : (h2 > 120 ? 120 : h2); nt = 4 + (h2 + 8 - lo); p_a = lo; p_b = r0 + (w >> 1); }
             else { const int cu = u - 4096; b = cu >> 4; hq = cu & 15; qrow = ML + b * 256 + 32 * w; nt = 4; }
             hk = hq;
         }
@@ -322,65 +351,105 @@
         { const bf16_t* qp = P.Q + (size_t)(qrow + r32) * QPITCH + hq * QH + hi * 8;
 #pragma unroll
           for (int d0 = 0; d0 < ND0; ++d0) qf[d0] = *(const bf16x8*)(qp + d0 * 16); }
-        float mrun = -1e30f, lrun = 0.f;
-        if (VAR == 1) { mrun = P.sink[hq] * LOG2E; lrun = (hi == 0) ? 1.f : 0.f; }
         f32x16 o0 = {}, o1 = {};
-        const bf16_t* kbase = P.K + ((size_t)b * KVLEN + (tid >> 3)) * KPITCH + hk * 64 + (tid & 7) * 8;
-        const bf16_t* pebase = P.KPE + ((size_t)b * KVLEN + (tid >> 2)) * 32 + (tid & 3) * 8;
-        const bf16_t* vbase = P.VT + ((size_t)(b * VCOLS + hk * 64 + (tid >> 3))) * KVLEN + (tid & 7) * 8;
+        const unsigned koff = (unsigned)(((b * KVLEN + (tid >> 3)) * KPITCH + hk * 64 + (tid & 7) * 8) * 2);
+        const unsigned peoff = (unsigned)(((b * KVLEN + (tid >> 2)) * 32 + (tid & 3) * 8) * 2);
+        const unsigned voff = (unsigned)(((b * VCOLS + hk * 64 + (tid >> 3)) * KVLEN + (tid & 7) * 8) * 2);
         u32x4 kreg, pereg = {}, vreg;
-#define TILE_KPOS(t) ((t) < 4 ? 64 * (t) : (VAR == 0 ? 64 * (t) : (VAR == 1 ? 256 + p_a + 64 * ((t) - 4) : 256 + 64 * (p_a + (t) - 4))))
-#define TILE_LOAD(t) do { const int kp_ = TILE_KPOS(t); kreg = *(const u32x4*)(kbase + (size_t)kp_ * KPITCH); \
-        if (VAR == 0 && tid < 256) pereg = *(const u32x4*)(pebase + (size_t)kp_ * 32); vreg = *(const u32x4*)(vbase + kp_); } while (0)
-#define TILE_STORE(buf) do { LAS unsigned char* kb_ = lds + (buf) * ABUF; *(LAS u32x4*)(kb_ + (tid >> 3) * KP + (tid & 7) * 16) = kreg; \
-        if (VAR == 0 && tid < 256) *(LAS u32x4*)(kb_ + (tid >> 2) * KP + 128 + (tid & 3) * 16) = pereg; \
-        *(LAS u32x4*)(kb_ + KT_BYTES + (tid >> 3) * VP + (tid & 7) * 16) = vreg; } while (0)
-        TILE_LOAD(0); TILE_STORE(0); __syncthreads();
+#define TILE_KPOS(t) (VAR == 0 ? 64 * (((t) + rot >= nt) ? (t) + rot - nt : (t) + rot) : ((t) < 4 ? 64 * (t) : (VAR == 1 ? 256 + p_a + 64 * ((t) - 4) : 256 + 64 * (p_a + (t) - 4))))
+#define LOADK(t) do { const int kp_ = TILE_KPOS(t); kreg = *(const u32x4*)((const char*)P.K + (size_t)(koff + (unsigned)(kp_ * KPITCH * 2))); if (VAR == 0 && tid < 256) pereg = *(const u32x4*)((const char*)P.KPE + (size_t)(peoff + (unsigned)(kp_ * 64))); } while (0)
+#define LOADV(t) do { const int kp_ = TILE_KPOS(t); vreg = *(const u32x4*)((const char*)P.VT + (size_t)(voff + (unsigned)(kp_ * 2))); } while (0)
+#define STOREK(buf) do { LAS unsigned char* kb_ = lds + (buf) * ABUF; *(LAS u32x4*)(kb_ + (tid >> 3) * KP + (tid & 7) * 16) = kreg; \
+        if (VAR == 0 && tid < 256) *(LAS u32x4*)(kb_ + (tid >> 2) * KP + 128 + (tid & 3) * 16) = pereg; } while (0)
+#define STOREV(buf) do { *(LAS u32x4*)(lds + (buf) * ABUF + KT_BYTES + (tid >> 3) * VP + (tid & 7) * 16) = vreg; } while (0)
+#define NEED(t) (((t) < 4) ? true : (VAR == 1 ? ((p_a + 64 * ((t) - 4) + 63 >= p_b - 128) && (p_a + 64 * ((t) - 4) <= p_b + 31 + 128)) : (VAR == 2 ? ((p_a + (t) - 4 >= na_rs) && (p_a + (t) - 4 < na_rs + 8)) : true)))
+#define QK_TILE(P0, P1, buf, CINIT) do { const LAS unsigned char* kt_ = lds + (buf) * ABUF; P0 = (CINIT); P1 = (CINIT); \
+        _Pragma("unroll") for (int d0 = 0; d0 < ND0; ++d0) { \
+            const bf16x8 k0_ = *(const LAS bf16x8*)(kt_ + r32 * KP + d0 * 32 + hi * 16); const bf16x8 k1_ = *(const LAS bf16x8*)(kt_ + (32 + r32) * KP + d0 * 32 + hi * 16); \
+            P0 = __builtin_amdgcn_mfma_f32_32x32x16_bf16(k0_, qf[d0], P0, 0, 0, 0); P1 = __builtin_amdgcn_mfma_f32_32x32x16_bf16(k1_, qf[d0], P1, 0, 0, 0); } } while (0)
+#define MASK_TILE(P0, P1, t) do { \
+        if (VAR == 1 && (t) >= 4) { const int d0_ = p_a + 64 * ((t) - 4) - (p_b + r32) + 4 * hi + 128; \
+            _Pragma("unroll") for (int r = 0; r < 16; ++r) { const int dd = d0_ + (r & 3) + 8 * (r >> 2); if ((unsigned)dd > 256u) P0[r] = -1e30f; if ((unsigned)(dd + 32) > 256u) P1[r] = -1e30f; } } \
+        if (VAR == 2 && (t) >= 4) { int c = (qrow & 63) + r32; asm volatile("" : "+v"(c)); const int kr = p_a + (t) - 4; int cs = c - 8; cs = cs < 0 ? 0 : (cs > 48 ? 48 : cs); const LAS float* brow = bias_lds + (kr - p_b + 7) * 31; \
+            _Pragma("unroll") for (int r = 0; r < 16; ++r) { const int kc = 4 * hi + (r & 3) + 8 * (r >> 2); \
+                { int bi = kc - c + 15; bi = bi < 0 ? 0 : (bi > 30 ? 30 : bi); P0[r] = ((unsigned)(kc - cs) < 16u) ? P0[r] + brow[bi] : -1e30f; } \
+                { int bi = kc + 32 - c + 15; bi = bi < 0 ? 0 : (bi > 30 ? 30 : bi); P1[r] = ((unsigned)(kc + 32 - cs) < 16u) ? P1[r] + brow[bi] : -1e30f; } } } } while (0)
+        const int rot = (VAR == 0 && !isctx) ? ((vcu & 31) * 4 + (vcu >> 5)) % 132 : 0;
+        int na_rs = 0; if (VAR == 2) { na_rs = p_b - 4; na_rs = na_rs < 0 ? 0 : (na_rs > 120 ? 120 : na_rs); }
+        LOADK(0); LOADV(0); STOREK(0); STOREV(0);
+        if (nt > 1) { LOADK(1); STOREK(1); }
+        __syncthreads();
+        f32x16 pc0, pc1; const f32x16 zero16 = {};
+        QK_TILE(pc0, pc1, 0, zero16);
+        float mref = rowmax32(pc0, pc1), lrun = 0.f;
+        if (VAR == 1) { const float sk = P.sink[hq] * LOG2E; mref = __builtin_fmaxf(mref, sk); lrun = (hi == 0) ? __builtin_amdgcn_exp2f(sk - mref) : 0.f; }
+        f32x16 negm = {};
+        if (USE_NEGM) {
+#pragma unroll
+            for (int r = 0; r < 16; ++r) { pc0[r] -= mref; pc1[r] -= mref; negm[r] = -mref; }
+        }
+        float rmc = 0.f;
+        bool need_c = true;
+        __syncthreads();
         for (int t = 0; t < nt; ++t) {
-            if (t + 1 < nt) TILE_LOAD(t + 1);
-            bool need = true;
-            if (VAR == 1 && t >= 4) { const int lp = p_a + 64 * (t - 4); need = (lp + 63 >= p_b - 128) && (lp <= p_b + 31 + 128); }
-            if (VAR == 2 && t >= 4) { const int kr = p_a + t - 4; int rs = p_b - 4; rs = rs < 0 ? 0 : (rs > 120 ? 120 : rs); need = (kr >= rs) && (kr < rs + 8); }
-            if (need) {
-                const LAS unsigned char* kt = lds + (t & 1) * ABUF; const LAS unsigned char* vt = kt + KT_BYTES;
-                f32x16 p0 = {}, p1 = {};
-#pragma unroll
-                for (int d0 = 0; d0 < ND0; ++d0) {
-                    const bf16x8 k0 = *(const LAS bf16x8*)(kt + r32 * KP + d0 * 32 + hi * 16);
-                    const bf16x8 k1 = *(const LAS bf16x8*)(kt + (32 + r32) * KP + d0 * 32 + hi * 16);
-                    p0 = __builtin_amdgcn_mfma_f32_32x32x16_bf16(k0, qf[d0], p0, 0, 0, 0);
-                    p1 = __builtin_amdgcn_mfma_f32_32x32x16_bf16(k1, qf[d0], p1, 0, 0, 0);
+            const bool hn = (t + 1 < nt);
+            if (hn) { const int t2 = (t + 2 < nt) ? t + 2 : nt - 1; LOADK(t2); LOADV(t + 1); }
+            const bool need_n = hn && NEED(t + 1);
+            if (need_c && __any(rmc > THR)) {
+                const float dl = __builtin_fmaxf(rmc, 0.f), f = __builtin_amdgcn_exp2f(-dl);
+                mref += dl; lrun *= f;
+#pragma unroll
+                for (int r = 0; r < 16; ++r) { if (USE_NEGM) { pc0[r] -= dl; pc1[r] -= dl; negm[r] = -mref; } o0[r] *= f; o1[r] *= f; }
+            }
+            f32x16 pn0 = {}, pn1 = {};
+            float rmn = -1e30f;
+            if (VAR != 2 && need_c && need_n) {
+                const LAS unsigned char* kt_ = lds + ((t + 1) & 1) * ABUF; const LAS unsigned char* vt_ = lds + (t & 1) * ABUF + KT_BYTES;
+                bf16x8 kf[2 * ND0], vf[8]; u32x4 w0, w1, w2, w3; float sacc = 0.f;
+#define KRD(d0) do { kf[2 * (d0)] = *(const LAS bf16x8*)(kt_ + r32 * KP + (d0) * 32 + hi * 16); kf[2 * (d0) + 1] = *(const LAS bf16x8*)(kt_ + (32 + r32) * KP + (d0) * 32 + hi * 16); } while (0)
+#define VRD(kk) do { vf[2 * (kk)] = *(const LAS bf16x8*)(vt_ + r32 * VP + (kk) * 32 + hi * 16); vf[2 * (kk) + 1] = *(const LAS bf16x8*)(vt_ + (32 + r32) * VP + (kk) * 32 + hi * 16); } while (0)
+#define EX4(Pv, a, W, lo) do { if (!USE_NEGM) { Pv[a] -= mref; Pv[a + 1] -= mref; Pv[a + 2] -= mref; Pv[a + 3] -= mref; } Pv[a] = __builtin_amdgcn_exp2f(Pv[a]); Pv[a + 1] = __builtin_amdgcn_exp2f(Pv[a + 1]); Pv[a + 2] = __builtin_amdgcn_exp2f(Pv[a + 2]); Pv[a + 3] = __builtin_amdgcn_exp2f(Pv[a + 3]); \
+        sacc += Pv[a]; sacc += Pv[a + 1]; sacc += Pv[a + 2]; sacc += Pv[a + 3]; if (lo) { W.x = cvtpk(Pv[a], Pv[a + 1]); W.y = cvtpk(Pv[a + 2], Pv[a + 3]); } else { W.z = cvtpk(Pv[a], Pv[a + 1]); W.w = cvtpk(Pv[a + 2], Pv[a + 3]); } } while (0)
+#define SB() __builtin_amdgcn_sched_barrier(0)
+#define QKP(d0, C0, C1) do { pn0 = __builtin_amdgcn_mfma_f32_32x32x16_bf16(kf[2 * (d0)], qf[d0], C0, 0, 0, 0); pn1 = __builtin_amdgcn_mfma_f32_32x32x16_bf16(kf[2 * (d0) + 1], qf[d0], C1, 0, 0, 0); } while (0)
+#define PVP(kk, W) do { const bf16x8 pb_ = __builtin_bit_cast(bf16x8, W); o0 = __builtin_amdgcn_mfma_f32_32x32x16_bf16(vf[2 * (kk)], pb_, o0, 0, 0, 0); o1 = __builtin_amdgcn_mfma_f32_32x32x16_bf16(vf[2 * (kk) + 1], pb_, o1, 0, 0, 0); } while (0)
+                KRD(0); KRD(1); SB();
+                QKP(0, negm, negm); EX4(pc0, 0, w0, true); KRD(2); SB();
+                QKP(1, pn0, pn1); EX4(pc0, 4, w0, false); KRD(3); SB();
+                if (ND0 > 4) {
+                    QKP(2, pn0, pn1); EX4(pc0, 8, w1, true); KRD(4); SB();
+                    QKP(3, pn0, pn1); EX4(pc0, 12, w1, false); KRD(5); SB();
+                    QKP(4, pn0, pn1); EX4(pc1, 0, w2, true); VRD(0); SB();
+                    QKP(5, pn0, pn1); EX4(pc1, 4, w2, false); VRD(1); SB();
+                } else {
+                    QKP(2, pn0, pn1); EX4(pc0, 8, w1, true); VRD(0); SB();
+                    QKP(3, pn0, pn1); EX4(pc0, 12, w1, false); VRD(1); SB();
+                    EX4(pc1, 0, w2, true); EX4(pc1, 4, w2, false); SB();
                 }
-                if (VAR == 1 && t >= 4) {
-                    const int d0_ = p_a + 64 * (t - 4) - (p_b + r32) + 4 * hi + 128;
-#pragma unroll
-                    for (int r = 0; r < 16; ++r) { const int dd = d0_ + (r & 3) + 8 * (r >> 2);
-                        if ((unsigned)dd > 256u) p0[r] = -1e30f; if ((unsigned)(dd + 32) > 256u) p1[r] = -1e30f; }
-                }
-                if (VAR == 2 && t >= 4) {
-                    const int kr = p_a + t - 4, c = (qrow & 63) + r32; int cs = c - 8; cs = cs < 0 ? 0 : (cs > 48 ? 48 : cs);
-                    const LAS float* brow = bias_lds + (kr - p_b + 7) * 31;
-#pragma unroll
-                    for (int r = 0; r < 16; ++r) { const int kc = 4 * hi + (r & 3) + 8 * (r >> 2);
-                        { int bi = kc - c + 15; bi = bi < 0 ? 0 : (bi > 30 ? 30 : bi); p0[r] = ((unsigned)(kc - cs) < 16u) ? p0[r] + brow[bi] : -1e30f; }
-                        { int bi = kc + 32 - c + 15; bi = bi < 0 ? 0 : (bi > 30 ? 30 : bi); p1[r] = ((unsigned)(kc + 32 - cs) < 16u) ? p1[r] + brow[bi] : -1e30f; } }
-                }
-                float rm = fmaxf(p0[0], p1[0]);
-#pragma unroll
-                for (int r = 1; r < 16; ++r) rm = fmaxf(rm, fmaxf(p0[r], p1[r]));
-                rm = fmaxf(rm, shfl_xor_l(rm, 32, lane));
-                const float mn = fmaxf(mrun, rm), f = __builtin_amdgcn_exp2f(mrun - mn); mrun = mn;
+                PVP(0, w0); EX4(pc1, 8, w3, true); VRD(2); SB();
+                PVP(1, w1); EX4(pc1, 12, w3, false); VRD(3); SB();
+                lrun += sacc;
+                PVP(2, w2); MASK_TILE(pn0, pn1, t + 1); SB();
+                PVP(3, w3); rmn = rowmax32(pn0, pn1); if (!USE_NEGM) rmn -= mref; SB();
+#undef KRD
+#undef VRD
+#undef EX4
+#undef SB
+#undef QKP
+#undef PVP
+            } else {
+            if (need_n) QK_TILE(pn0, pn1, (t + 1) & 1, negm);
+            if (need_c) {
                 float sum = 0.f;
 #pragma unroll
-                for (int r = 0; r < 16; ++r) { p0[r] = __builtin_amdgcn_exp2f(p0[r] - mn); p1[r] = __builtin_amdgcn_exp2f(p1[r] - mn); sum += p0[r] + p1[r]; }
-                lrun = lrun * f + sum;
-#pragma unroll
-                for (int r = 0; r < 16; ++r) { o0[r] *= f; o1[r] *= f; }
+                for (int r = 0; r < 16; ++r) { if (!USE_NEGM) { pc0[r] -= mref; pc1[r] -= mref; } pc0[r] = __builtin_amdgcn_exp2f(pc0[r]); pc1[r] = __builtin_amdgcn_exp2f(pc1[r]); sum += pc0[r]; sum += pc1[r]; }
+                lrun += sum;
                 bf16x8 pk[4];
-                { u32x4 a; a.x = cvtpk(p0[0], p0[1]); a.y = cvtpk(p0[2], p0[3]); a.z = cvtpk(p0[4], p0[5]); a.w = cvtpk(p0[6], p0[7]); pk[0] = __builtin_bit_cast(bf16x8, a); }
-                { u32x4 a; a.x = cvtpk(p0[8], p0[9]); a.y = cvtpk(p0[10], p0[11]); a.z = cvtpk(p0[12], p0[13]); a.w = cvtpk(p0[14], p0[15]); pk[1] = __builtin_bit_cast(bf16x8, a); }
-                { u32x4 a; a.x = cvtpk(p1[0], p1[1]); a.y = cvtpk(p1[2], p1[3]); a.z = cvtpk(p1[4], p1[5]); a.w = cvtpk(p1[6], p1[7]); pk[2] = __builtin_bit_cast(bf16x8, a); }
-                { u32x4 a; a.x = cvtpk(p1[8], p1[9]); a.y = cvtpk(p1[10], p1[11]); a.z = cvtpk(p1[12], p1[13]); a.w = cvtpk(p1[14], p1[15]); pk[3] = __builtin_bit_cast(bf16x8, a); }
+                { u32x4 a; a.x = cvtpk(pc0[0], pc0[1]); a.y = cvtpk(pc0[2], pc0[3]); a.z = cvtpk(pc0[4], pc0[5]); a.w = cvtpk(pc0[6], pc0[7]); pk[0] = __builtin_bit_cast(bf16x8, a); }
+                { u32x4 a; a.x = cvtpk(pc0[8], pc0[9]); a.y = cvtpk(pc0[10], pc0[11]); a.z = cvtpk(pc0[12], pc0[13]); a.w = cvtpk(pc0[14], pc0[15]); pk[1] = __builtin_bit_cast(bf16x8, a); }
+                { u32x4 a; a.x = cvtpk(pc1[0], pc1[1]); a.y = cvtpk(pc1[2], pc1[3]); a.z = cvtpk(pc1[4], pc1[5]); a.w = cvtpk(pc1[6], pc1[7]); pk[2] = __builtin_bit_cast(bf16x8, a); }
+                { u32x4 a; a.x = cvtpk(pc1[8], pc1[9]); a.y = cvtpk(pc1[10], pc1[11]); a.z = cvtpk(pc1[12], pc1[13]); a.w = cvtpk(pc1[14], pc1[15]); pk[3] = __builtin_bit_cast(bf16x8, a); }
+                const LAS unsigned char* vt = lds + (t & 1) * ABUF + KT_BYTES;
 #pragma unroll
                 for (int kk = 0; kk < 4; ++kk) {
                     const bf16x8 v0 = *(const LAS bf16x8*)(vt + r32 * VP + kk * 32 + hi * 16);
@@ -389,12 +458,20 @@
                     o1 = __builtin_amdgcn_mfma_f32_32x32x16_bf16(v1, pk[kk], o1, 0, 0, 0);
                 }
             }
-            if (t + 1 < nt) TILE_STORE((t + 1) & 1);
+            if (need_n) { MASK_TILE(pn0, pn1, t + 1); rmn = rowmax32(pn0, pn1); if (!USE_NEGM) rmn -= mref; }
+            }
+            if (hn) { STOREK(t & 1); STOREV((t + 1) & 1); }
             __syncthreads();
+            pc0 = pn0; pc1 = pn1; rmc = rmn; need_c = need_n;
         }
 #undef TILE_KPOS
-#undef TILE_LOAD
-#undef TILE_STORE
+#undef LOADK
+#undef LOADV
+#undef STOREK
+#undef STOREV
+#undef NEED
+#undef QK_TILE
+#undef MASK_TILE
         const float lt = lrun + shfl_xor_l(lrun, 32, lane), inv = 1.f / lt;
         bf16_t* op = P.O + (size_t)(qrow + r32) * DM + hq * 64 + 4 * hi;
 #pragma unroll
@@ -406,9 +483,71 @@
 }
 
 constexpr size_t MiB = 1u << 20;
+constexpr size_t WS_BAR = 983040  ;
 constexpr size_t WS_MOD = 0, WS_SSQ = 1 * MiB, WS_ROPE16 = 3 * MiB, WS_ROPE32 = 4 * MiB, WS_KPE = 6 * MiB, WS_XC = 12 * MiB;
 constexpr size_t WS_W1T = 20 * MiB, WS_W2T = 52 * MiB, WS_MLA = 84 * MiB  , WS_SWA = 94 * MiB  , WS_NA = 99 * MiB  ;
-constexpr size_t WS_H = 108 * MiB, WS_Q = 240 * MiB, WS_K = 438 * MiB, WS_VT = 570 * MiB, WS_O = 702 * MiB, WS_LAT = 702 * MiB, WS_HID = 240 * MiB, WS_END = 834 * MiB;
+constexpr size_t WS_H = 108 * MiB, WS_Q = 240 * MiB, WS_K = 438 * MiB, WS_VT = 570 * MiB, WS_O = 702 * MiB, WS_LAT = 702 * MiB, WS_HID = 240 * MiB, WS_NBIAS = 834 * MiB  , WS_SSQN = 836 * MiB  , WS_END = 840 * MiB;
+
+#define XB_TMO      128
+#define XB_XCNT(j)  (256  + 64 * (j))
+#define XB_XSUB(j)  (1280 + 64 * (j))
+#define XB_XGEN(j)  (2304 + 64 * (j))
+#define XB_TOP      3328
+#define XB_TOPGEN   3392
+#define XCD_BAR_WORDS 3456
+#define XB_SPIN_CAP (1u << 18)
+__device__ __forceinline__ unsigned xb_ld(unsigned* p)              { return __hip_atomic_load(p, __ATOMIC_RELAXED, __HIP_MEMORY_SCOPE_AGENT); }
+__device__ __forceinline__ unsigned xb_add(unsigned* p, unsigned v) { return __hip_atomic_fetch_add(p, v, __ATOMIC_RELAXED, __HIP_MEMORY_SCOPE_AGENT); }
+__device__ __forceinline__ unsigned xb_xcc_id() { return (unsigned)__builtin_amdgcn_s_getreg((3 << 11) | 20) & 0xFu; }
+#define XB_SPIN(cond, bar) do { unsigned _sp = 0; while (cond) { __builtin_amdgcn_s_sleep(1); \
+    if ((++_sp & 255u) == 0u) { if (xb_ld(&(bar)[XB_TMO])) break; if (_sp > XB_SPIN_CAP) { atomicAdd(&(bar)[XB_TMO], 1u); break; } } } } while (0)
+struct XcdBarrier { unsigned* bar; unsigned x; volatile LAS unsigned* st; };
+__device__ __forceinline__ XcdBarrier xcd_barrier_post(unsigned* bar, volatile LAS unsigned* st, bool t0) {
+    XcdBarrier b; b.bar = bar; b.x = xb_xcc_id(); b.st = st;
+    if (t0) (void)xb_add(&bar[XB_XCNT(b.x)], 1u);
+    return b;
+}
+__device__ __forceinline__ void xcd_barrier_complete(unsigned* bar, unsigned x, unsigned& nloc, unsigned& nx) {
+    const unsigned G = gridDim.x * gridDim.y * gridDim.z;
+    unsigned sum, cnt, mine, sp = 0u;
+    for (;;) {
+        sum = 0u; cnt = 0u; mine = 0u;
+#pragma unroll
+        for (unsigned j = 0; j < 16; ++j) { const unsigned c = xb_ld(&bar[XB_XCNT(j)]); sum += c; cnt += (c > 0u) ? 1u : 0u; mine = (j == x) ? c : mine; }
+        if (sum == G) break;
+        __builtin_amdgcn_s_sleep(1);
+        if ((++sp & 255u) == 0u) { if (xb_ld(&bar[XB_TMO])) break; if (sp > XB_SPIN_CAP) { atomicAdd(&bar[XB_TMO], 1u); break; } }
+    }
+    nloc = mine > 0u ? mine : 1u; nx = cnt > 0u ? cnt : 1u;
+}
+__device__ __forceinline__ void xcd_barrier(const XcdBarrier& b, bool t0) {
+    asm volatile("s_waitcnt vmcnt(0)" ::: "memory");
+    __syncthreads();
+    if (t0) {
+        unsigned* bar = b.bar; unsigned bx = b.x; asm volatile("" : "+s"(bar), "+s"(bx));
+        __builtin_amdgcn_s_waitcnt(0);
+        unsigned nloc = b.st[0], nx = b.st[1];
+        if (nloc == 0u) { xcd_barrier_complete(bar, bx, nloc, nx); b.st[0] = nloc; b.st[1] = nx; }
+        const unsigned old = xb_add(&bar[XB_XSUB(bx)], 1u);
+        const unsigned gen = old / nloc;
+        if (old + 1u == (gen + 1u) * nloc) {
+            __builtin_amdgcn_fence(__ATOMIC_RELEASE, "agent");
+            asm volatile("s_waitcnt vmcnt(0)" ::: "memory");
+            const unsigned og = xb_add(&bar[XB_TOP], 1u);
+            const unsigned tg = og / nx;
+            if (og + 1u == (tg + 1u) * nx) xb_add(&bar[XB_TOPGEN], 1u);
+            else XB_SPIN(xb_ld(&bar[XB_TOPGEN]) == tg, bar);
+            __builtin_amdgcn_fence(__ATOMIC_ACQUIRE, "agent");
+            xb_add(&bar[XB_XGEN(bx)], 1u);
+            asm volatile("s_waitcnt vmcnt(0)" ::: "memory");
+        } else {
+            XB_SPIN(xb_ld(&bar[XB_XGEN(bx)]) == gen, bar);
+            __builtin_amdgcn_fence(__ATOMIC_ACQUIRE, "agent");
+            asm volatile("s_waitcnt vmcnt(0)" ::: "memory");
+        }
+    }
+    __syncthreads();
+}
 
 __device__ __forceinline__ float wave_sum(float v, int lane) {
 #pragma unroll
@@ -436,22 +575,44 @@
 
 struct Args { const float* in[23]; float* out; unsigned char* ws; };
 
-__device__ __forceinline__ void norm_pass(const float* xl, const float* xc, const float* g, const float* mod, int sh_off, int sc_off, bf16_t* H, int Mrows, int gw, int NGW) {
+__device__ __forceinline__ void norm_pass0(const float* xl, const float* xc, const float* g, const float* mod, int sc_off, bf16_t* H, float* ssq, int gw, int NGW) {
     int lane = lane_id(); asm volatile("" : "+v"(lane));
-    for (int row = gw; row < Mrows; row += NGW) {
+    for (int row = gw; row < MT; row += NGW) {
         const bool isctx = row >= ML;
         const float* xr = isctx ? xc + (size_t)(row - ML) * DM : xl + (size_t)row * DM;
         const float* mp = mod + (isctx ? 8 : (row >> 13)) * 6144;
         f32x4 v[4]; float ss = 0.f;
 #pragma unroll
         for (int j = 0; j < 4; ++j) { v[j] = *(const f32x4*)(xr + 4 * lane + 256 * j); ss += (v[j][0] * v[j][0] + v[j][1] * v[j][1]) + (v[j][2] * v[j][2] + v[j][3] * v[j][3]); }
-        const float rstd = rsqrtf(wave_sum(ss, lane) * (1.f / DM) + EPS);
+        ss = wave_sum(ss, lane);
+        if (lane == 0) ssq[row] = ss;
 #pragma unroll
         for (int j = 0; j < 4; ++j) { const int col = 4 * lane + 256 * j;
-            const f32x4 gg = *(const f32x4*)(g + col), sh = *(const f32x4*)(mp + sh_off + col), sc = *(const f32x4*)(mp + sc_off + col);
-            const f32x4 y = v[j] * rstd * gg * (sc + 1.f) + sh;
+            const f32x4 gg = *(const f32x4*)(g + col), sc = *(const f32x4*)(mp + sc_off + col);
+            const f32x4 y = v[j] * gg * (sc + 1.f);
             u32x2 o; o.x = cvtpk(y[0], y[1]); o.y = cvtpk(y[2], y[3]); *(u32x2*)(H + (size_t)row * DM + col) = o; }
     }
+}
+__device__ __forceinline__ void nbias_item(LAS unsigned char* lds, const float* W, int N, int n0, const float* mod, int sh_off, float* out, int wave, int lane) {
+    LAS float* shl = (LAS float*)(lds + 65536); LAS float* red = (LAS float*)(lds + 102400);
+    const int tid = wave * 64 + lane;
+    for (int i = tid; i < 9 * 1024; i += 512) shl[i] = mod[(i >> 10) * 6144 + sh_off + (i & 1023)];
+    __syncthreads();
+    const int n = n0 + lane; const bool ok = n < N;
+    const float* Wp = W + (ok ? n : 0);
+    float s0 = 0, s1 = 0, s2 = 0, s3 = 0, s4 = 0, s5 = 0, s6 = 0, s7 = 0, s8 = 0;
+#pragma unroll 8
+    for (int k = wave * 128; k < wave * 128 + 128; ++k) { const float wv = Wp[(size_t)k * N];
+        s0 += shl[k] * wv; s1 += shl[1024 + k] * wv; s2 += shl[2048 + k] * wv; s3 += shl[3072 + k] * wv; s4 += shl[4096 + k] * wv;
+        s5 += shl[5120 + k] * wv; s6 += shl[6144 + k] * wv; s7 += shl[7168 + k] * wv; s8 += shl[8192 + k] * wv; }
+    LAS float* rp = red + wave * 576 + lane;
+    rp[0] = s0; rp[64] = s1; rp[128] = s2; rp[192] = s3; rp[256] = s4; rp[320] = s5; rp[384] = s6; rp[448] = s7; rp[512] = s8;
+    __syncthreads();
+    for (int i = tid; i < 576; i += 512) { float sum = 0.f;
+#pragma unroll
+        for (int ww = 0; ww < 8; ++ww) sum += red[ww * 576 + i];
+        const int b = i >> 6, l = i & 63; if (n0 + l < N) out[b * 4096 + n0 + l] = sum; else if (n0 + l < 4096) out[b * 4096 + n0 + l] = 0.f; }
+    __syncthreads();
 }
 
 __global__ void __launch_bounds__(512, 2) fwd_megakernel(Args a) {
@@ -463,6 +624,11 @@
     const int vcu = (G % 8 == 0) ? (bid % 8) * (G / 8) + bid / 8 : bid;
     const int gw = vcu * 8 + wave, NGW = G * 8;
     unsigned char* ws = a.ws;
+    volatile LAS unsigned* bar_st = (volatile LAS unsigned*)(lds + 131072 + 64);
+    if (wave == 0 && lane_id() < 2) bar_st[lane_id()] = 0u;
+    __syncthreads();
+    XcdBarrier xbar = xcd_barrier_post((unsigned*)(ws + WS_BAR), bar_st, wave == 0 && lane_id() == 0);
+#define GRID_BAR() xcd_barrier(xbar, wave == 0 && lane_id() == 0)
     const float* x_in = a.in[0]; const float* c_in = a.in[1]; const float* ctx_in = a.in[2]; const float* cctx_in = a.in[3];
     const float* ada_w = a.in[4]; const float* ada_b = a.in[5]; const float* norm_mix_g = a.in[6]; const float* norm_mlp_g = a.in[7]; const float* norm_out_g = a.in[8];
     float* MOD = (float*)(ws + WS_MOD); float* SSQ = (float*)(ws + WS_SSQ);
@@ -471,6 +637,7 @@
     bf16_t* H = (bf16_t*)(ws + WS_H); bf16_t* Qb = (bf16_t*)(ws + WS_Q); bf16_t* Kb = (bf16_t*)(ws + WS_K); bf16_t* VTb = (bf16_t*)(ws + WS_VT);
     bf16_t* Ob = (bf16_t*)(ws + WS_O); bf16_t* LAT = (bf16_t*)(ws + WS_LAT); bf16_t* HID = (bf16_t*)(ws + WS_HID);
     float* X = a.out;
+    float* NBIAS = (float*)(ws + WS_NBIAS); float* SSQN = (float*)(ws + WS_SSQN);
 
     {
         const int lane = lane_id(), tid = wave * 64 + lane;
@@ -522,73 +689,85 @@
         for (int i = gw * 64 + lane; i < 8192 * 32; i += NGW * 64) { const int t = i >> 5, p = i & 31; const int f = p & 15; const float pos = (float)(p < 16 ? (t >> 6) : (t & 63));
             const float ang = pos * __builtin_amdgcn_exp2f(-(float)f * (13.287712379549449f / 16.f)); float sn, cs; sincos_red(ang, sn, cs); ROPE32[2 * i] = cs; ROPE32[2 * i + 1] = sn; }
         for (int i = gw * 64 + lane; i < 4 * MT; i += NGW * 64) SSQ[i] = 0.f;
+        for (int i = gw * 64 + lane; i < 8 * MT; i += NGW * 64) SSQN[i] = 0.f;
     }
     grid.sync();
+    {
+        const int lane = lane_id();
+        for (int it = bid; it < 8 + 24 + 48 + 8 + 256; it += G) {
+            int r = it; const float* W; int N, L, which, blk;
+            if (r < 8) { W = a.in[11]; N = 416; L = 0; which = 0; blk = r; }
+            else if ((r -= 8) < 24) { W = a.in[17]; N = 1536; L = 1; which = 0; blk = r; }
+            else if ((r -= 24) < 48) { W = a.in[20]; N = 3072; L = 2; which = 0; blk = r; }
+            else if ((r -= 48) < 8) { W = a.in[11] + (size_t)DM * 416; N = 416; L = 3; which = 0; blk = r; }
+            else { r -= 8; L = r >> 6; blk = r & 63; W = a.in[9] + (size_t)L * DM * FF; N = FF; which = 1; }
+            nbias_item(lds, W, N, blk * 64, MOD + (size_t)L * 9 * 6144, which ? 3072 : 0, NBIAS + (size_t)(L * 2 + which) * 9 * 4096, wave, lane);
+        }
+        norm_pass0(x_in, ctx_in, norm_mix_g, MOD, 1024, H, SSQN, gw, NGW);
+    }
+    GRID_BAR();
 
     for (int L = 0; L < 4; ++L) {
         const int kind = L % 3, jl = L / 3; const bool last = (L == 3);
         const float* modL = MOD + (size_t)L * 9 * 6144;
         const float* xl = (L == 0) ? x_in : X; const float* xc = (L == 0) ? ctx_in : XC;
-        norm_pass(xl, xc, norm_mix_g + L * DM, modL, 0, 1024, H, MT, gw, NGW);
-        grid.sync();
+        const float* ssqn1 = SSQN + (size_t)(2 * L) * MT; const float* nbias1 = NBIAS + (size_t)(L * 2) * 9 * 4096;
         if (kind == 0) {
             unsigned char* mb = ws + WS_MLA + (size_t)jl * 5 * MiB;
             float* ssq_q = SSQ + (size_t)jl * 2 * MT; float* ssq_kv = ssq_q + MT;
             {
                 pg8::Gemm g{H, (const bf16_t*)mb, MT, 512, DM, DM, DM}; pg8::StaticOrder S; S.init(MT, 512, G, bid);
-                EpiLat E{LAT, ssq_q, ssq_kv, KPE, ROPE16};
+                EpiLat E{LAT, ssq_q, ssq_kv, KPE, ROPE16, ssqn1, nbias1};
                 pg8::gemm_phase<EpiLat, pg8::StaticOrder, true>(lds, g, S, E, wave);
             }
-            grid.sync();
+            GRID_BAR();
             {
                 pg8::Gemm g{LAT, (const bf16_t*)(mb + 1 * MiB), MT, 1536, 256, 512, 256}; pg8::StaticOrder S; S.init(MT, 1536, G, bid);
-                EpiProj<0> E{Qb, nullptr, nullptr, ROPE16, ssq_q, 0.10206207261596577f * LOG2E};
+                EpiProj<0> E{Qb, nullptr, nullptr, ROPE16, ssq_q, 0.10206207261596577f * LOG2E, nullptr};
                 pg8::gemm_phase<EpiProj<0>, pg8::StaticOrder, true>(lds, g, S, E, wave);
             }
             {
                 pg8::Gemm g{LAT + 256, (const bf16_t*)(mb + 1 * MiB + 768 * 1024), MT, 2048, 128, 512, 128}; pg8::StaticOrder S; S.init(MT, 2048, G, bid);
-                EpiProj<1> E{nullptr, Kb, VTb, nullptr, ssq_kv, 1.f};
+                EpiProj<1> E{nullptr, Kb, VTb, nullptr, ssq_kv, 1.f, nullptr};
                 pg8::gemm_phase<EpiProj<1>, pg8::StaticOrder, true>(lds, g, S, E, wave);
             }
         } else if (kind == 1) {
             pg8::Gemm g{H, (const bf16_t*)(ws + WS_SWA), MT, 1536, DM, DM, DM}; pg8::StaticOrder S; S.init(MT, 1536, G, bid);
-            EpiProj<2> E{Qb, Kb, VTb, ROPE32, nullptr, 0.125f * LOG2E};
+            EpiProj<2> E{Qb, Kb, VTb, ROPE32, ssqn1, 0.125f * LOG2E, nbias1};
             pg8::gemm_phase<EpiProj<2>, pg8::StaticOrder, true>(lds, g, S, E, wave);
         } else {
             pg8::Gemm g{H, (const bf16_t*)(ws + WS_NA), MT, 3072, DM, DM, DM}; pg8::StaticOrder S; S.init(MT, 3072, G, bid);
-            EpiProj<3> E{Qb, Kb, VTb, nullptr, nullptr, 0.125f * LOG2E};
+            EpiProj<3> E{Qb, Kb, VTb, nullptr, ssqn1, 0.125f * LOG2E, nbias1};
             pg8::gemm_phase<EpiProj<3>, pg8::StaticOrder, true>(lds, g, S, E, wave);
         }
-        grid.sync();
+        GRID_BAR();
         {
             AttnP P{Qb, Kb, KPE, VTb, Ob, a.in[18], a.in[21], last ? 4096 : 4096 + 128};
             if (kind == 0) attn_phase<0>(lds, P, vcu, G, wave);
             else if (kind == 1) attn_phase<1>(lds, P, vcu, G, wave);
             else attn_phase<2>(lds, P, vcu, G, wave);
         }
-        grid.sync();
+        GRID_BAR();
         const int Mres = last ? ML : MT;
         {
             const bf16_t* wo = (const bf16_t*)(kind == 0 ? ws + WS_MLA + (size_t)jl * 5 * MiB + 3 * MiB : (kind == 1 ? ws + WS_SWA + 3 * MiB : ws + WS_NA + 6 * MiB));
             pg8::Gemm g{Ob, wo, Mres, DM, DM, DM, DM}; pg8::StaticOrder S; S.init(Mres, DM, G, bid);
-            EpiResid E{xl, xc, X, XC, modL + 2048};
+            EpiResid E{xl, xc, X, XC, modL + 2048, H, norm_mlp_g + L * DM, modL + 4096, SSQN + (size_t)(2 * L + 1) * MT};
             pg8::gemm_phase<EpiResid, pg8::StaticOrder, true>(lds, g, S, E, wave);
         }
-        grid.sync();
-        norm_pass(X, XC, norm_mlp_g + L * DM, modL, 3072, 4096, H, Mres, gw, NGW);
-        grid.sync();
+        GRID_BAR();
         {
             pg8::Gemm g{H, (const bf16_t*)(ws + WS_W1T + (size_t)L * 8 * MiB), Mres, FF, DM, DM, DM}; pg8::StaticOrder S; S.init(Mres, FF, G, bid);
-            EpiSqRelu E{HID, FF};
+            EpiSqRelu E{HID, FF, SSQN + (size_t)(2 * L + 1) * MT, NBIAS + (size_t)(L * 2 + 1) * 9 * 4096};
             pg8::gemm_phase<EpiSqRelu, pg8::StaticOrder, true>(lds, g, S, E, wave);
         }
-        grid.sync();
+        GRID_BAR();
         {
             pg8::Gemm g{HID, (const bf16_t*)(ws + WS_W2T + (size_t)L * 8 * MiB), Mres, DM, FF, FF, FF}; pg8::StaticOrder S; S.init(Mres, DM, G, bid);
-            EpiResid E{X, XC, X, XC, modL + 5120};
+            EpiResid E{X, XC, X, XC, modL + 5120, last ? nullptr : H, norm_mix_g + (L + 1) * DM, MOD + (size_t)(L + 1) * 9 * 6144 + 1024, SSQN + (size_t)(2 * L + 2) * MT};
             pg8::gemm_phase<EpiResid, pg8::StaticOrder, true>(lds, g, S, E, wave);
         }
-        grid.sync();
+        GRID_BAR();
     }
     int lane = lane_id(); asm volatile("" : "+v"(lane));
     for (int row = gw; row < ML; row += NGW) {
@@ -615,6 +794,7 @@
         grid = cus * per_cu;
     }
     if (grid < 0) return;
+    if (hipMemsetAsync((char*)d_ws + WS_BAR, 0, XCD_BAR_WORDS * 4, stream) != hipSuccess) { fprintf(stderr, "kernel_launch: memset of the barrier words failed\n"); return; }
     Args a{};
     for (int i = 0; i < 23; ++i) a.in[i] = (const float*)d_in[i];
     a.out = (float*)d_out; a.ws = (unsigned char*)d_ws;
```

New measurement: 15.24 ms. -8.1%, faster.
